# Performance work log

Measured on AMD Instinct MI355X. Metric: run time of the kernel, lower is better.

## Reference

```python
"""One inference step of a chunk-causal hybrid streaming encoder (1 layer), two request groups, shared weights.

Layer (sandwich norm + adaLN conditioning, parallel head groups):
  shift/scale/gate (x2) = silu(c) @ w_ada + b_ada
  h = RMSNorm_pre(x) * (1 + scale1) + shift1
  u = h @ w_in  -> columns [diff q | diff k | diff v | sb q | sb k | sb v]
  mix = concat(differential attention (4 heads, ALiBi, chunk mask), stick-breaking attention (8 heads, strictly causal))
  x = x + gate1 * RMSNorm_post(mix @ w_out)
  x = x + gate2 * RMSNorm_post(relu(h2 @ w_up)^2 @ w_down),  h2 = RMSNorm_pre(x) * (1 + scale2) + shift2

Inputs: x_prompt (BATCH, SEQ, D_MODEL), x_sample (DEC_BATCH, DEC_SEQ, D_MODEL),
  c_prompt (BATCH, D_MODEL), c_sample (DEC_BATCH, D_MODEL),
  cache_diff_k, cache_diff_v (DEPTH, DEC_BATCH, PAST_LEN, DIFF_HEADS, 2*HEAD_DIM),
  cache_sb_k, cache_sb_v (DEPTH, DEC_BATCH, PAST_LEN, SB_HEADS, HEAD_DIM), then weights.
Output tuple:
  (y_prompt (BATCH, SEQ, D_MODEL), y_sample (DEC_BATCH, DEC_SEQ, D_MODEL),
   diff_k_prompt, diff_v_prompt (DEPTH, BATCH, SEQ, DIFF_HEADS, 2*HEAD_DIM),
   sb_k_prompt, sb_v_prompt (DEPTH, BATCH, SEQ, SB_HEADS, HEAD_DIM),
   diff_k_sample, diff_v_sample (DEPTH, DEC_BATCH, DEC_SEQ, DIFF_HEADS, 2*HEAD_DIM),
   sb_k_sample, sb_v_sample (DEPTH, DEC_BATCH, DEC_SEQ, SB_HEADS, HEAD_DIM))
"""
import math
import jax, jax.numpy as jnp
from jax import lax
import numpy as np

D_MODEL = 1024
BATCH = 8
SEQ = 2048
DEPTH = 1
DEC_BATCH = 16
DEC_SEQ = 64
PAST_LEN = 2048

CHUNK = 64
Q_BLOCK = 128
HEAD_DIM = 64
DIFF_HEADS = 4
SB_HEADS = 8
DIFF_WIDTH = DIFF_HEADS * 2 * HEAD_DIM
SB_WIDTH = SB_HEADS * HEAD_DIM
MIX_WIDTH = DIFF_WIDTH + SB_WIDTH
IN_WIDTH = 3 * MIX_WIDTH
D_FF = 4 * D_MODEL
EPS = 1e-6
NEG = -1e30


def rmsnorm(x, g):
    xf = x.astype(jnp.float32)
    y = xf * lax.rsqrt(jnp.mean(xf * xf, axis=-1, keepdims=True) + EPS)
    return (y * g.astype(jnp.float32)).astype(x.dtype)


def alibi_slopes():
    return jnp.asarray(2.0 ** (-8.0 * np.arange(1, DIFF_HEADS + 1) / DIFF_HEADS), dtype=jnp.float32)


def lambda_init(layer):
    return 0.8 - 0.6 * math.exp(-0.3 * layer)


def modulate(c, w_ada, b_ada):
    m = jax.nn.silu(c) @ w_ada + b_ada
    return jnp.split(m[:, None, :], 6, axis=-1)


def split_proj(u):
    b, t, _ = u.shape
    cuts = [DIFF_WIDTH, 2 * DIFF_WIDTH, 3 * DIFF_WIDTH, 3 * DIFF_WIDTH + SB_WIDTH, 3 * DIFF_WIDTH + 2 * SB_WIDTH]
    qd, kd, vd, qs, ks, vs = jnp.split(u, cuts, axis=-1)
    qd = qd.reshape(b, t, DIFF_HEADS, 2, HEAD_DIM)
    kd = kd.reshape(b, t, DIFF_HEADS, 2 * HEAD_DIM)
    vd = vd.reshape(b, t, DIFF_HEADS, 2 * HEAD_DIM)
    qs = qs.reshape(b, t, SB_HEADS, HEAD_DIM)
    ks = ks.reshape(b, t, SB_HEADS, HEAD_DIM)
    vs = vs.reshape(b, t, SB_HEADS, HEAD_DIM)
    return qd, kd, vd, qs, ks, vs


def mix_queries(qd, qs, q_pos, kd, vd, ks, vs, k_pos, lam, subln_g, lam_init):
    '''Both head groups for a block of queries against all given keys.
    qd (B,Tq,Hd,2,d), qs (B,Tq,Hs,d), kd/vd (B,Tk,Hd,2d), ks/vs (B,Tk,Hs,d). Returns (B,Tq,MIX_WIDTH) f32.'''
    f32 = jnp.float32
    b, tk = kd.shape[0], kd.shape[1]
    tq = qd.shape[1]
    scale = HEAD_DIM ** -0.5
    kd2 = kd.reshape(b, tk, DIFF_HEADS, 2, HEAD_DIM)
    s = jnp.einsum('bqhmd,bkhmd->bhmqk', qd.astype(f32), kd2.astype(f32)) * scale
    dist = jnp.abs(q_pos[:, None] - k_pos[None, :]).astype(f32)
    s = s - alibi_slopes()[None, :, None, None, None] * dist
    visible = (k_pos[None, :] // CHUNK) <= (q_pos[:, None] // CHUNK)
    p = jax.nn.softmax(jnp.where(visible, s, NEG), axis=-1)
    a = p[:, :, 0] - lam * p[:, :, 1]
    od = jnp.einsum('bhqk,bkhe->bqhe', a, vd.astype(f32))
    od = rmsnorm(od, subln_g) * (1.0 - lam_init)
    z = jnp.einsum('bqhd,bkhd->bhqk', qs.astype(f32), ks.astype(f32)) * scale
    earlier = k_pos[None, :] < q_pos[:, None]
    log_keep = jnp.where(earlier, jax.nn.log_sigmoid(-z), 0.0)
    between = lax.cumsum(log_keep, axis=3, reverse=True) - log_keep
    w = jnp.where(earlier, jnp.exp(jax.nn.log_sigmoid(z) + between), 0.0)
    osb = jnp.einsum('bhqk,bkhd->bqhd', w, vs.astype(f32))
    return jnp.concatenate([od.reshape(b, tq, DIFF_WIDTH), osb.reshape(b, tq, SB_WIDTH)], axis=-1)


def prompt_mix(qd, kd, vd, qs, ks, vs, lam, subln_g, lam_init):
    b, s = qd.shape[0], qd.shape[1]
    nblk = s // Q_BLOCK
    k_pos = jnp.arange(s)
    qd_blocks = qd.reshape(b, nblk, Q_BLOCK, DIFF_HEADS, 2, HEAD_DIM).swapaxes(0, 1)
    qs_blocks = qs.reshape(b, nblk, Q_BLOCK, SB_HEADS, HEAD_DIM).swapaxes(0, 1)

    def blk(args):
        i, qd_b, qs_b = args
        q_pos = i * Q_BLOCK + jnp.arange(Q_BLOCK)
        return mix_queries(qd_b, qs_b, q_pos, kd, vd, ks, vs, k_pos, lam, subln_g, lam_init)

    out = lax.map(blk, (jnp.arange(nblk), qd_blocks, qs_blocks))
    return out.swapaxes(0, 1).reshape(b, s, MIX_WIDTH)


def sample_mix(qd, kd, vd, qs, ks, vs, ck_d, cv_d, ck_s, cv_s, lam, subln_g, lam_init):
    past, t = ck_d.shape[1], qd.shape[1]
    q_pos = past + jnp.arange(t)
    k_pos = jnp.arange(past + t)
    kd_all = jnp.concatenate([ck_d.astype(kd.dtype), kd], axis=1)
    vd_all = jnp.concatenate([cv_d.astype(vd.dtype), vd], axis=1)
    ks_all = jnp.concatenate([ck_s.astype(ks.dtype), ks], axis=1)
    vs_all = jnp.concatenate([cv_s.astype(vs.dtype), vs], axis=1)
    return mix_queries(qd, qs, q_pos, kd_all, vd_all, ks_all, vs_all, k_pos, lam, subln_g, lam_init)


def pre(x, g, shift, scale):
    return rmsnorm(x, g) * (1.0 + scale) + shift


def post_add(x, y, g, gate):
    return x + gate * rmsnorm(y, g)


def ffn(h, w_up, w_down):
    return jnp.square(jax.nn.relu(h @ w_up)) @ w_down


def setup_inputs(seed: int = 0) -> dict:
    key = jax.random.key(seed)
    ks = jax.random.split(key, 24)
    f32 = jnp.float32
    nrm = lambda k, shape, s: jax.random.normal(k, shape, f32) * s
    gain = lambda k, shape: 1.0 + 0.1 * jax.random.normal(k, shape, f32)
    return {
        'x_prompt': nrm(ks[0], (BATCH, SEQ, D_MODEL), 1.0),
        'x_sample': nrm(ks[1], (DEC_BATCH, DEC_SEQ, D_MODEL), 1.0),
        'c_prompt': nrm(ks[2], (BATCH, D_MODEL), 1.0),
        'c_sample': nrm(ks[3], (DEC_BATCH, D_MODEL), 1.0),
        'cache_diff_k': nrm(ks[4], (DEPTH, DEC_BATCH, PAST_LEN, DIFF_HEADS, 2 * HEAD_DIM), 1.0),
        'cache_diff_v': nrm(ks[5], (DEPTH, DEC_BATCH, PAST_LEN, DIFF_HEADS, 2 * HEAD_DIM), 1.0),
        'cache_sb_k': nrm(ks[6], (DEPTH, DEC_BATCH, PAST_LEN, SB_HEADS, HEAD_DIM), 1.0),
        'cache_sb_v': nrm(ks[7], (DEPTH, DEC_BATCH, PAST_LEN, SB_HEADS, HEAD_DIM), 1.0),
        'w_ada': nrm(ks[8], (DEPTH, D_MODEL, 6 * D_MODEL), 0.2 * D_MODEL ** -0.5),
        'b_ada': nrm(ks[9], (DEPTH, 6 * D_MODEL), 0.02),
        'g_pre_mix': gain(ks[10], (DEPTH, D_MODEL)),
        'g_post_mix': gain(ks[11], (DEPTH, D_MODEL)),
        'w_in': nrm(ks[12], (DEPTH, D_MODEL, IN_WIDTH), D_MODEL ** -0.5),
        'lambda_q1': nrm(ks[13], (DEPTH, HEAD_DIM), 0.1),
        'lambda_k1': nrm(ks[14], (DEPTH, HEAD_DIM), 0.1),
        'lambda_q2': nrm(ks[15], (DEPTH, HEAD_DIM), 0.1),
        'lambda_k2': nrm(ks[16], (DEPTH, HEAD_DIM), 0.1),
        'diff_subln_g': gain(ks[17], (DEPTH, 2 * HEAD_DIM)),
        'w_out': nrm(ks[18], (DEPTH, MIX_WIDTH, D_MODEL), MIX_WIDTH ** -0.5),
        'g_pre_ffn': gain(ks[19], (DEPTH, D_MODEL)),
        'g_post_ffn': gain(ks[20], (DEPTH, D_MODEL)),
        'w_up': nrm(ks[21], (DEPTH, D_MODEL, D_FF), D_MODEL ** -0.5),
        'w_down': nrm(ks[22], (DEPTH, D_FF, D_MODEL), D_FF ** -0.5),
    }


def reference(x_prompt, x_sample, c_prompt, c_sample, cache_diff_k, cache_diff_v, cache_sb_k, cache_sb_v,
              w_ada, b_ada, g_pre_mix, g_post_mix, w_in, lambda_q1, lambda_k1, lambda_q2, lambda_k2,
              diff_subln_g, w_out, g_pre_ffn, g_post_ffn, w_up, w_down):
    hp, hs = x_prompt, x_sample
    dkp, dvp, skp, svp, dks, dvs, sks, svs = [], [], [], [], [], [], [], []
    for l in range(DEPTH):
        lam_init = lambda_init(l)
        f32 = jnp.float32
        lam = (jnp.exp(jnp.sum(lambda_q1[l].astype(f32) * lambda_k1[l].astype(f32)))
               - jnp.exp(jnp.sum(lambda_q2[l].astype(f32) * lambda_k2[l].astype(f32))) + lam_init)
        sh1p, sc1p, ga1p, sh2p, sc2p, ga2p = modulate(c_prompt, w_ada[l], b_ada[l])
        sh1s, sc1s, ga1s, sh2s, sc2s, ga2s = modulate(c_sample, w_ada[l], b_ada[l])
        qd, kd, vd, qs, ks_, vs = split_proj(pre(hp, g_pre_mix[l], sh1p, sc1p) @ w_in[l])
        mix_p = prompt_mix(qd, kd, vd, qs, ks_, vs, lam, diff_subln_g[l], lam_init).astype(hp.dtype)
        hp = post_add(hp, mix_p @ w_out[l], g_post_mix[l], ga1p)
        hp = post_add(hp, ffn(pre(hp, g_pre_ffn[l], sh2p, sc2p), w_up[l], w_down[l]), g_post_ffn[l], ga2p)
        dkp.append(kd); dvp.append(vd); skp.append(ks_); svp.append(vs)
        qd, kd, vd, qs, ks_, vs = split_proj(pre(hs, g_pre_mix[l], sh1s, sc1s) @ w_in[l])
        mix_s = sample_mix(qd, kd, vd, qs, ks_, vs, cache_diff_k[l], cache_diff_v[l], cache_sb_k[l], cache_sb_v[l],
                           lam, diff_subln_g[l], lam_init).astype(hs.dtype)
        hs = post_add(hs, mix_s @ w_out[l], g_post_mix[l], ga1s)
        hs = post_add(hs, ffn(pre(hs, g_pre_ffn[l], sh2s, sc2s), w_up[l], w_down[l]), g_post_ffn[l], ga2s)
        dks.append(kd); dvs.append(vd); sks.append(ks_); svs.append(vs)
    diff_k_prompt = jnp.stack(dkp)
    diff_v_prompt = jnp.stack(dvp)
    sb_k_prompt = jnp.stack(skp)
    sb_v_prompt = jnp.stack(svp)
    diff_k_sample = jnp.stack(dks)
    diff_v_sample = jnp.stack(dvs)
    sb_k_sample = jnp.stack(sks)
    sb_v_sample = jnp.stack(svs)
    return (hp, hs, diff_k_prompt, diff_v_prompt, sb_k_prompt, sb_v_prompt,
            diff_k_sample, diff_v_sample, sb_k_sample, sb_v_sample)
```

## Files before the change

kernel.hip:

```cpp
#include <hip/hip_runtime.h>
#include <hip/hip_cooperative_groups.h>
#include <cstdio>
#include <cstdint>
namespace cg = cooperative_groups;
namespace pg8 {
#define PG8_LAS __attribute__((address_space(3)))
typedef unsigned short bf16_t;
typedef short bf16x8 __attribute__((ext_vector_type(8)));
typedef float f32x4 __attribute__((ext_vector_type(4)));
typedef unsigned u32x4 __attribute__((ext_vector_type(4)));
constexpr int BM = 256, BK = 64, HALF = 128, HTB = HALF * BK * 2  , STAGE_BYTES = 8 * HTB, NXCD = 8, WGM = 8;

__host__ __device__ __forceinline__ int lds_byte(int r, int c) { const int st = (r >> 4) * 2 + (c >> 5), rr = r & 15, cc = c & 31, ob = rr * 64 + cc * 2; return st * 1024 + (ob ^ (((ob >> 9) & 1) << 5)); }
__host__ __device__ __forceinline__ void stage_rc(int b, int& R, int& C) { const int st = b / 1024, sb = b % 1024, swz = sb ^ (((sb >> 9) & 1) << 5); R = (st >> 1) * 16 + swz / 64; C = (st & 1) * 32 + (swz % 64) / 2; }
__host__ __device__ __forceinline__ int perm32(int rho) { const int n = rho >> 4, i = rho & 15; return 8 * (i >> 2) + 4 * n + (i & 3); }

struct Unit { int pm, pn; };
struct Gemm { const bf16_t* A; const bf16_t* Bt; int M, N, K; };

struct StaticOrder {
    int nM, nN, nwg, G, c;
    __host__ __device__ void init(int M, int N, int G_, int c_) { nM = M / BM; nN = N / BM; nwg = nM * nN; G = G_; c = c_; }
    __host__ __device__ bool next(int i, Unit& u) const {
        const long L = (long)i * G + c; if (L >= nwg) return false;
        int wgid = (int)L; { const int q = nwg / NXCD, r = nwg % NXCD, xcd = wgid % NXCD, off = wgid / NXCD; wgid = (xcd < r ? xcd * (q + 1) : r * (q + 1) + (xcd - r) * q) + off; }
        const int nig = WGM * nN, gid = wgid / nig, fm = gid * WGM, gsz = (nM - fm) < WGM ? (nM - fm) : WGM;
        u.pm = fm + ((wgid % nig) % gsz); u.pn = (wgid % nig) / gsz; return true;
    }
    __device__ __forceinline__ void a_ready(const Unit&) const {}
    __device__ __forceinline__ void done(const Unit&) const {}
};

__device__ __forceinline__ unsigned cvt_pk_bf16(float lo, float hi) { unsigned r; asm volatile("v_cvt_pk_bf16_f32 %0, %1, %2" : "=v"(r) : "v"(lo), "v"(hi)); return r; }
typedef float f32x2 __attribute__((ext_vector_type(2)));
__device__ __forceinline__ f32x2 gelu_pk(f32x2 v) {
    const f32x2 av = __builtin_elementwise_abs(v), d = av * 0.2316418882f + 1.0f;
    f32x2 t; t.x = __builtin_amdgcn_rcpf(d.x); t.y = __builtin_amdgcn_rcpf(d.y);
    f32x2 q = t * 0.5307027145f + (-0.7265760135f); q = q * t + 0.7107068705f; q = q * t + (-0.142248368f); q = q * t + 0.127414796f; q = q * t;
    const f32x2 s = (v * v) * (-0.72134752044f);
    f32x2 e; e.x = __builtin_amdgcn_exp2f(s.x); e.y = __builtin_amdgcn_exp2f(s.y);
    const f32x2 m = v * (q * e), r = v - m;
    f32x2 o; o.x = v.x < 0.f ? m.x : r.x; o.y = v.y < 0.f ? m.y : r.y; return o;
}

template <int ACT  > struct EpiBf16 {
    static constexpr bool PERM = true, AFTER_DRAIN = false; static_assert(ACT == 0 || ACT == 1, "EpiBf16: ACT is 0 (none) or 1 (gelu_pk)");
    bf16_t* O; int ldc; const float* bias; int split_cols; size_t split_stride; float scale0;
    __device__ __forceinline__ void operator()(const f32x4 (&acc)[2][2][4][2], const Unit& u, int wr, int wc, int fr, int fq) const {
        const int row0 = u.pm * BM + wr * 64 + fr; int colt = u.pn * BM; bf16_t* base = O;
        float sc = 1.f; if (split_cols) { const int t = colt / split_cols; base += (size_t)t * split_stride; colt -= t * split_cols; if (t == 0) sc = scale0; }
        const int col0 = colt + wc * 32 + 8 * fq, bcol0 = u.pn * BM + wc * 32 + 8 * fq;
        f32x4 bv[2][2];
#pragma unroll
        for (int bj = 0; bj < 2; ++bj)
#pragma unroll
            for (int n = 0; n < 2; ++n) bv[bj][n] = bias ? *(const f32x4*)(bias + bcol0 + bj * HALF + 4 * n) : (f32x4){0.f, 0.f, 0.f, 0.f};
#pragma unroll
        for (int ai = 0; ai < 2; ++ai)
#pragma unroll
            for (int m = 0; m < 4; ++m) { bf16_t* rowp = base + (size_t)(row0 + ai * HALF + m * 16) * ldc + col0;
#pragma unroll
                for (int bj = 0; bj < 2; ++bj) { f32x4 v0 = acc[ai][bj][m][0] + bv[bj][0], v1 = acc[ai][bj][m][1] + bv[bj][1];
                    if (ACT == 1) { f32x2 a = gelu_pk((f32x2){v0[0], v0[1]}), b = gelu_pk((f32x2){v0[2], v0[3]}), c = gelu_pk((f32x2){v1[0], v1[1]}), d = gelu_pk((f32x2){v1[2], v1[3]});
                        v0 = (f32x4){a.x, a.y, b.x, b.y}; v1 = (f32x4){c.x, c.y, d.x, d.y}; }
                    v0 = v0 * sc; v1 = v1 * sc; u32x4 w; w.x = cvt_pk_bf16(v0[0], v0[1]); w.y = cvt_pk_bf16(v0[2], v0[3]); w.z = cvt_pk_bf16(v1[0], v1[1]); w.w = cvt_pk_bf16(v1[2], v1[3]);
                    *(u32x4*)(rowp + bj * HALF) = w; } }
    }
};

template <class Epi, class Sched, bool ALIGN_EPI = false, bool SP2 = false>
__device__ __forceinline__ void gemm_phase(PG8_LAS unsigned char* lds, const Gemm g, const Sched& S, const Epi& E) {
    const int tid = threadIdx.x, wid = __builtin_amdgcn_readfirstlane(tid >> 6), lane = tid & 63, wr = wid >> 2, wc = wid & 3, fr = lane & 15, fq = lane >> 4;
    const int K = g.K, nt = K / BK;
    unsigned voffA[2], voffB[2];
#pragma unroll
    for (int i = 0; i < 2; ++i) { int R, C; stage_rc(tid * 16 + i * 8192, R, C); const int Rb = Epi::PERM ? ((R & ~31) + perm32(R & 31)) : R;
        voffA[i] = (unsigned)(R * K + C) * 2u; voffB[i] = (unsigned)(Rb * K + C) * 2u; }
    const size_t kstep = (size_t)(BK * 2);
    const size_t hstep = (size_t)HALF * K * 2;
    const size_t tstep = 2 * hstep;
    const unsigned ldsw = (unsigned)wid * 1024u;
    const int aoff = lds_byte(wr * 64 + fr, fq * 8), boff = lds_byte(wc * 32 + fr, fq * 8);
#define PG8_SA(b, h) (((b) * 2 + (h)) * HTB)
#define PG8_SB(b, h) ((4 + (b) * 2 + (h)) * HTB)
#define PG8_STAGE(bufoff, gbase, voff) do { _Pragma("unroll") for (int _i = 0; _i < 2; ++_i) \
        __builtin_amdgcn_global_load_lds((const unsigned*)((const char*)(gbase) + (voff)[_i]), (PG8_LAS unsigned*)(lds + (bufoff) + ldsw + _i * 8192), 16, 0, 0); } while (0)
#define PG8_LDA(dst, b, h) do { _Pragma("unroll") for (int m = 0; m < 4; ++m) _Pragma("unroll") for (int k = 0; k < 2; ++k) dst[m][k] = *(const PG8_LAS bf16x8*)(lds + PG8_SA(b, h) + aoff + m * 2048 + k * 1024); } while (0)
#define PG8_LDB(dst, b, h) do { _Pragma("unroll") for (int n = 0; n < 2; ++n) _Pragma("unroll") for (int k = 0; k < 2; ++k) dst[n][k] = *(const PG8_LAS bf16x8*)(lds + PG8_SB(b, h) + boff + n * 2048 + k * 1024); } while (0)
#define PG8_MMA(ai, bj, At, Bt) do { __builtin_amdgcn_s_setprio(1); _Pragma("unroll") for (int m = 0; m < 4; ++m) _Pragma("unroll") for (int n = 0; n < 2; ++n) _Pragma("unroll") for (int k = 0; k < 2; ++k) \
        acc[ai][bj][m][n] = __builtin_amdgcn_mfma_f32_16x16x32_bf16(Bt[n][k], At[m][k], acc[ai][bj][m][n], 0, 0, 0); __builtin_amdgcn_s_setprio(0); } while (0)
#define PG8_WAIT_V(n) asm volatile("s_waitcnt vmcnt(" #n ")" ::: "memory")
#define PG8_WAIT_L(n) asm volatile("s_waitcnt lgkmcnt(" #n ")" ::: "memory")
#define PG8_BAR __builtin_amdgcn_s_barrier()
#define PG8_SCHED __builtin_amdgcn_sched_barrier(0)
    Unit cur, nxt; int ui = 0;
    if (!S.next(0, cur)) return;
    f32x4 acc[2][2][4][2];
#pragma unroll
    for (int a = 0; a < 2; ++a)
#pragma unroll
        for (int b = 0; b < 2; ++b)
#pragma unroll
            for (int m = 0; m < 4; ++m)
#pragma unroll
                for (int n = 0; n < 2; ++n) acc[a][b][m][n] = (f32x4){0.f, 0.f, 0.f, 0.f};
    bf16x8 At[4][2], B0[2][2], B1[2][2];
    const char* cA = (const char*)g.A + (size_t)cur.pm * tstep; const char* cB = (const char*)g.Bt + (size_t)cur.pn * tstep;
    S.a_ready(cur);
    if constexpr (SP2) {
        PG8_STAGE(PG8_SB(0, 0), cB, voffB); PG8_STAGE(PG8_SB(0, 1), cB + hstep, voffB); PG8_STAGE(PG8_SA(0, 0), cA, voffA); PG8_STAGE(PG8_SA(0, 1), cA + hstep, voffA);
        if (wr == 1) PG8_BAR;
        PG8_WAIT_V(2); PG8_BAR;
        PG8_STAGE(PG8_SB(1, 0), cB + kstep, voffB); PG8_STAGE(PG8_SA(1, 0), cA + kstep, voffA); PG8_STAGE(PG8_SB(1, 1), cB + hstep + kstep, voffB);
        PG8_WAIT_V(6); PG8_BAR;
    } else {
        PG8_STAGE(PG8_SB(0, 0), cB, voffB); PG8_STAGE(PG8_SA(0, 0), cA, voffA); PG8_STAGE(PG8_SB(0, 1), cB + hstep, voffB); PG8_STAGE(PG8_SA(0, 1), cA + hstep, voffA);
        if (wr == 1) PG8_BAR;
        PG8_WAIT_V(4); PG8_BAR;
        PG8_STAGE(PG8_SB(1, 0), cB + kstep, voffB); PG8_STAGE(PG8_SA(1, 0), cA + kstep, voffA); PG8_STAGE(PG8_SB(1, 1), cB + hstep + kstep, voffB);
        PG8_WAIT_V(6); PG8_BAR;
    }
    for (;;) {
        const bool has_next = S.next(ui + 1, nxt);
        const char* nA = has_next ? (const char*)g.A + (size_t)nxt.pm * tstep : cA; const char* nB = has_next ? (const char*)g.Bt + (size_t)nxt.pn * tstep : cB;
        for (int t = 0; t < nt; t += 2) {
            const bool last = (t == nt - 2);
            const char* a1 = cA + (size_t)(t + 1) * kstep;
            const char* a2 = last ? nA : cA + (size_t)(t + 2) * kstep; const char* b2 = last ? nB : cB + (size_t)(t + 2) * kstep;
            const char* a3 = a2 + kstep; const char* b3 = b2 + kstep;
            if (last && has_next) S.a_ready(nxt);
            if constexpr (SP2) {
            PG8_LDB(B0, 0, 0); PG8_LDB(B1, 0, 1); PG8_SCHED; PG8_LDA(At, 0, 0); PG8_STAGE(PG8_SA(1, 1), a1 + hstep, voffA);
            PG8_WAIT_V(8); PG8_WAIT_L(0); PG8_BAR; PG8_MMA(0, 0, At, B0); PG8_MMA(0, 1, At, B1); PG8_BAR; PG8_SCHED;
            PG8_LDA(At, 0, 1); PG8_STAGE(PG8_SB(0, 0), b2, voffB); PG8_STAGE(PG8_SB(0, 1), b2 + hstep, voffB); PG8_STAGE(PG8_SA(0, 0), a2, voffA);
            PG8_WAIT_V(8); PG8_WAIT_L(0); PG8_BAR; PG8_MMA(1, 0, At, B0); PG8_MMA(1, 1, At, B1); PG8_BAR; PG8_SCHED;
            PG8_LDB(B0, 1, 0); PG8_LDB(B1, 1, 1); PG8_SCHED; PG8_LDA(At, 1, 0); PG8_STAGE(PG8_SA(0, 1), a2 + hstep, voffA);
            PG8_WAIT_V(8); PG8_WAIT_L(0); PG8_BAR; PG8_MMA(0, 0, At, B0); PG8_MMA(0, 1, At, B1); PG8_BAR; PG8_SCHED;
            PG8_LDA(At, 1, 1); PG8_STAGE(PG8_SB(1, 0), b3, voffB); PG8_STAGE(PG8_SB(1, 1), b3 + hstep, voffB); PG8_STAGE(PG8_SA(1, 0), a3, voffA);
            PG8_WAIT_V(8); PG8_WAIT_L(0); PG8_BAR; PG8_MMA(1, 0, At, B0); PG8_MMA(1, 1, At, B1); PG8_BAR; PG8_SCHED;
            } else {
            PG8_LDB(B0, 0, 0); PG8_SCHED; PG8_LDA(At, 0, 0); PG8_STAGE(PG8_SA(1, 1), a1 + hstep, voffA);
            PG8_WAIT_L(8); PG8_BAR; PG8_WAIT_L(0); PG8_MMA(0, 0, At, B0); PG8_BAR; PG8_SCHED;
            PG8_LDB(B1, 0, 1); PG8_STAGE(PG8_SB(0, 0), b2, voffB);
            PG8_BAR; PG8_WAIT_L(0); PG8_MMA(0, 1, At, B1); PG8_BAR;
            PG8_LDA(At, 0, 1); PG8_STAGE(PG8_SA(0, 0), a2, voffA);
            PG8_BAR; PG8_WAIT_L(0); PG8_MMA(1, 0, At, B0); PG8_BAR; PG8_SCHED;
            PG8_STAGE(PG8_SB(0, 1), b2 + hstep, voffB);
            PG8_WAIT_V(6); PG8_BAR; PG8_MMA(1, 1, At, B1); PG8_BAR;
            PG8_LDB(B0, 1, 0); PG8_SCHED; PG8_LDA(At, 1, 0); PG8_STAGE(PG8_SA(0, 1), a2 + hstep, voffA);
            PG8_WAIT_L(8); PG8_BAR; PG8_WAIT_L(0); PG8_MMA(0, 0, At, B0); PG8_BAR; PG8_SCHED;
            PG8_LDB(B1, 1, 1); PG8_STAGE(PG8_SB(1, 0), b3, voffB);
            PG8_BAR; PG8_WAIT_L(0); PG8_MMA(0, 1, At, B1); PG8_BAR;
            PG8_LDA(At, 1, 1); PG8_STAGE(PG8_SA(1, 0), a3, voffA);
            PG8_BAR; PG8_WAIT_L(0); PG8_MMA(1, 0, At, B0); PG8_BAR; PG8_SCHED;
            PG8_STAGE(PG8_SB(1, 1), b3 + hstep, voffB);
            PG8_WAIT_V(6); PG8_BAR; PG8_MMA(1, 1, At, B1); PG8_BAR;
            }
        }
        if constexpr (ALIGN_EPI) { if (wr == 0) PG8_BAR; }
        if constexpr (!Epi::AFTER_DRAIN) { E(acc, cur, wr, wc, fr, fq); S.done(cur); }
        if (!has_next) break;
#pragma unroll
        for (int a = 0; a < 2; ++a)
#pragma unroll
            for (int b = 0; b < 2; ++b)
#pragma unroll
                for (int m = 0; m < 4; ++m)
#pragma unroll
                    for (int n = 0; n < 2; ++n) acc[a][b][m][n] = (f32x4){0.f, 0.f, 0.f, 0.f};
        cur = nxt; cA = nA; cB = nB; ++ui;
        if constexpr (ALIGN_EPI) { if (wr == 1) PG8_BAR; }
    }
    PG8_WAIT_V(0);
    if constexpr (!ALIGN_EPI) { if (wr == 0) PG8_BAR; }
    PG8_BAR;
    if constexpr (Epi::AFTER_DRAIN) { E.fused(acc, cur, wr, wc, fr, fq, lds, wid, lane); S.done(cur); }
#undef PG8_SA
#undef PG8_SB
#undef PG8_STAGE
#undef PG8_LDA
#undef PG8_LDB
#undef PG8_MMA
#undef PG8_WAIT_V
#undef PG8_WAIT_L
#undef PG8_BAR
#undef PG8_SCHED
}
}

#ifndef REP_ATT
#define REP_ATT 1
#endif
#ifndef REP_GEMM
#define REP_GEMM 1
#endif
#ifndef REP_ROW
#define REP_ROW 1
#endif
#ifndef REP_SYNC
#define REP_SYNC 0
#endif
#ifndef REP_P0
#define REP_P0 1
#endif
constexpr int DM = 1024, NB = 8, SEQ = 2048, DB = 16, DSEQ = 64, PAST = 2048;
constexpr int MP = NB * SEQ, MS = DB * DSEQ, MT = MP + MS;
constexpr int NIN = 3072, DFF = 4096, NMOD = 6 * DM;
constexpr float EPS = 1e-6f;
constexpr float LOG2E = 1.4426950408889634f;
constexpr size_t O_KVP = (size_t)MT * DM;
constexpr size_t KVP_SZ = (size_t)MP * 512;
constexpr size_t O_KVS = O_KVP + 4 * KVP_SZ;
constexpr size_t KVS_SZ = (size_t)MS * 512;
constexpr size_t MiB = 1u << 20;
constexpr size_t WS_CTL = 0, WS_MOD = 1 * MiB, WS_WIN = 2 * MiB, WS_WOUT = 8 * MiB, WS_WUP = 10 * MiB, WS_WDN = 18 * MiB;
constexpr size_t WS_XN = 26 * MiB, WS_U = 60 * MiB, WS_MIX = 162 * MiB, WS_HB = 60 * MiB, WS_Y = 196 * MiB, WS_END = 264 * MiB;
static_assert(WS_XN + (size_t)MT * DM * 2 <= WS_U && WS_U + (size_t)MT * NIN * 2 <= WS_MIX && WS_MIX + (size_t)MT * DM * 2 <= WS_Y && WS_HB + (size_t)MT * DFF * 2 <= WS_Y && WS_Y + (size_t)MT * DM * 4 <= WS_END, "ws map");
constexpr int LDS_BYTES = 131072 + 1024;
constexpr int LDS_MISC = 131072;
constexpr int CW_BAR = 4096;
constexpr size_t CTL_ZERO_BYTES = 65536;

#define LAS __attribute__((address_space(3)))
#define DI __device__ __forceinline__
typedef unsigned short bf16_t;
typedef short bf16x8 __attribute__((ext_vector_type(8)));
typedef short s16x4 __attribute__((ext_vector_type(4)));
typedef float f32x4 __attribute__((ext_vector_type(4)));
typedef float f32x16 __attribute__((ext_vector_type(16)));
typedef unsigned u32x4 __attribute__((ext_vector_type(4)));
typedef unsigned u32x2 __attribute__((ext_vector_type(2)));
typedef float f32x2_t __attribute__((ext_vector_type(2)));
typedef __bf16 bf16x2_t __attribute__((ext_vector_type(2)));
DI unsigned cvtpk(float lo, float hi) { f32x2_t v = {lo, hi}; bf16x2_t b = __builtin_convertvector(v, bf16x2_t); return __builtin_bit_cast(unsigned, b); }
#define LDS_WAIT() asm volatile("s_waitcnt lgkmcnt(0)" ::: "memory")

namespace pg8 {
struct EpiQKV {
    static constexpr bool PERM = true, AFTER_DRAIN = false;
    bf16_t* U; float* out;
    __device__ __forceinline__ void operator()(const f32x4 (&acc)[2][2][4][2], const Unit& u, int wr, int wc, int fr, int fq) const {
        const int sec = u.pn >> 1;
        const bool kv = (sec == 1) || (sec == 2) || (sec == 4) || (sec == 5);
        const int kvi = (sec == 1) ? 0 : (sec == 2) ? 1 : (sec == 4) ? 2 : 3;
        const bool prompt = u.pm < (MP / BM);
        float* fbase = prompt ? out + O_KVP + (size_t)kvi * KVP_SZ : out + O_KVS + (size_t)kvi * KVS_SZ - (size_t)MP * 512;
        const int row0 = u.pm * BM + wr * 64 + fr, col0 = u.pn * BM + wc * 32 + 8 * fq, colsec = col0 - sec * 512;
#pragma unroll
        for (int ai = 0; ai < 2; ++ai)
#pragma unroll
            for (int m = 0; m < 4; ++m) { const int row = row0 + ai * HALF + m * 16;
#pragma unroll
                for (int bj = 0; bj < 2; ++bj) { const f32x4 v0 = acc[ai][bj][m][0], v1 = acc[ai][bj][m][1];
                    u32x4 w; w.x = cvt_pk_bf16(v0[0], v0[1]); w.y = cvt_pk_bf16(v0[2], v0[3]); w.z = cvt_pk_bf16(v1[0], v1[1]); w.w = cvt_pk_bf16(v1[2], v1[3]);
                    *(u32x4*)(U + (size_t)row * NIN + col0 + bj * HALF) = w;
                    if (kv) { float* d = fbase + (size_t)row * 512 + colsec + bj * HALF; *(f32x4*)d = v0; *(f32x4*)(d + 4) = v1; } } }
    }
};
struct EpiF32 {
    static constexpr bool PERM = true, AFTER_DRAIN = false;
    float* Y; int ldc;
    __device__ __forceinline__ void operator()(const f32x4 (&acc)[2][2][4][2], const Unit& u, int wr, int wc, int fr, int fq) const {
        const int row0 = u.pm * BM + wr * 64 + fr, col0 = u.pn * BM + wc * 32 + 8 * fq;
#pragma unroll
        for (int ai = 0; ai < 2; ++ai)
#pragma unroll
            for (int m = 0; m < 4; ++m) { float* rowp = Y + (size_t)(row0 + ai * HALF + m * 16) * ldc + col0;
#pragma unroll
                for (int bj = 0; bj < 2; ++bj) { *(f32x4*)(rowp + bj * HALF) = acc[ai][bj][m][0]; *(f32x4*)(rowp + bj * HALF + 4) = acc[ai][bj][m][1]; } }
    }
};
struct EpiRelu2 {
    static constexpr bool PERM = true, AFTER_DRAIN = false;
    bf16_t* O; int ldc;
    __device__ __forceinline__ void operator()(const f32x4 (&acc)[2][2][4][2], const Unit& u, int wr, int wc, int fr, int fq) const {
        const int row0 = u.pm * BM + wr * 64 + fr, col0 = u.pn * BM + wc * 32 + 8 * fq;
#pragma unroll
        for (int ai = 0; ai < 2; ++ai)
#pragma unroll
            for (int m = 0; m < 4; ++m) { bf16_t* rowp = O + (size_t)(row0 + ai * HALF + m * 16) * ldc + col0;
#pragma unroll
                for (int bj = 0; bj < 2; ++bj) { f32x4 v0 = acc[ai][bj][m][0], v1 = acc[ai][bj][m][1];
                    v0 = __builtin_elementwise_max(v0, (f32x4){0.f, 0.f, 0.f, 0.f}); v1 = __builtin_elementwise_max(v1, (f32x4){0.f, 0.f, 0.f, 0.f}); v0 = v0 * v0; v1 = v1 * v1;
                    u32x4 w; w.x = cvt_pk_bf16(v0[0], v0[1]); w.y = cvt_pk_bf16(v0[2], v0[3]); w.z = cvt_pk_bf16(v1[0], v1[1]); w.w = cvt_pk_bf16(v1[2], v1[3]);
                    *(u32x4*)(rowp + bj * HALF) = w; } }
    }
};
}

DI float wave_sum(float v) {
#pragma unroll
    for (int o = 1; o < 64; o <<= 1) v += __shfl_xor(v, o);
    return v;
}
DI unsigned f2bf(float f) { unsigned u = __builtin_bit_cast(unsigned, f); return (u + 0x7fffu + ((u >> 16) & 1u)) >> 16; }
DI unsigned pk2(float lo, float hi) { return f2bf(lo) | (f2bf(hi) << 16); }
DI float xswap_add(float v) { auto rr = __builtin_amdgcn_permlane32_swap(__float_as_uint(v), __float_as_uint(v), false, false); return __uint_as_float(rr[0]) + __uint_as_float(rr[1]); }
DI float xswap_max(float v) { auto rr = __builtin_amdgcn_permlane32_swap(__float_as_uint(v), __float_as_uint(v), false, false); return fmaxf(__uint_as_float(rr[0]), __uint_as_float(rr[1])); }

DI void p0_transpose_item(const float* W, int K, int N, bf16_t* WT, LAS float* scr, int item, int lane) {
    const int nblk = N / 32, kb = item / nblk, nb = item % nblk, k0 = 64 * kb, n0 = 32 * nb;
#pragma unroll 8
    for (int i = 0; i < 32; ++i) { const int kk = 2 * i + (lane >> 5); scr[kk * 33 + (lane & 31)] = W[(size_t)(k0 + kk) * N + n0 + (lane & 31)]; }
    LDS_WAIT();
    const int c = lane & 7;
#pragma unroll
    for (int j = 0; j < 4; ++j) { const int n = (lane >> 3) + 8 * j; const LAS float* s = scr + (8 * c) * 33 + n;
        u32x4 o; o.x = pk2(s[0 * 33], s[1 * 33]); o.y = pk2(s[2 * 33], s[3 * 33]); o.z = pk2(s[4 * 33], s[5 * 33]); o.w = pk2(s[6 * 33], s[7 * 33]);
        *(u32x4*)(WT + (size_t)(n0 + n) * K + k0 + 8 * c) = o; }
    LDS_WAIT();
}
DI void p0_modulate_block(const float* cp, const float* cs, const float* w_ada, const float* b_ada, float* mod, LAS unsigned char* lds, int item, int tid, int lane, int wave) {
    LAS float* scr = (LAS float*)(lds + wave * 16384);
    LAS float* red = (LAS float*)(lds + wave * 16384 + 12288);
    for (int e = lane; e < 24 * 128; e += 64) { const int bi = e >> 7, j = e & 127;
        const float v = (bi < 8) ? cp[bi * DM + 128 * wave + j] : cs[(bi - 8) * DM + 128 * wave + j];
        scr[e] = v / (1.f + __expf(-v)); }
    LDS_WAIT();
    const int kh = lane >> 5;
    const float* wp = w_ada + (size_t)(128 * wave + 64 * kh) * NMOD + item * 32 + (lane & 31);
    float acc[24];
#pragma unroll
    for (int bi = 0; bi < 24; ++bi) acc[bi] = 0.f;
#pragma unroll 4
    for (int j4 = 0; j4 < 16; ++j4) {
        float wv[4];
#pragma unroll
        for (int q = 0; q < 4; ++q) wv[q] = wp[(size_t)(4 * j4 + q) * NMOD];
#pragma unroll
        for (int bi = 0; bi < 24; ++bi) { const f32x4 sv = *(const LAS f32x4*)(scr + bi * 128 + 64 * kh + 4 * j4); acc[bi] += (sv.x * wv[0] + sv.y * wv[1]) + (sv.z * wv[2] + sv.w * wv[3]); }
    }
#pragma unroll
    for (int bi = 0; bi < 24; ++bi) acc[bi] += __shfl_xor(acc[bi], 32);
    if (lane < 32) {
#pragma unroll
        for (int bi = 0; bi < 24; ++bi) red[bi * 32 + lane] = acc[bi]; }
    __syncthreads();
    for (int e = tid; e < 24 * 32; e += 512) { float sum = 0.f;
#pragma unroll
        for (int w8 = 0; w8 < 8; ++w8) sum += ((const LAS float*)(lds + w8 * 16384 + 12288))[e];
        const int c = item * 32 + (e & 31); mod[(e >> 5) * NMOD + c] = sum + b_ada[c]; }
    __syncthreads();
}

DI int row_bi(int row) { return row < MP ? (row >> 11) : 8 + ((row - MP) >> 6); }
DI void p1_row(const float* xrow, const float* mod, const float* g, bf16_t* orow, int bi, int lane) {
    const f32x4* xr = (const f32x4*)xrow + lane; f32x4 v[4]; float s = 0.f;
#pragma unroll
    for (int j = 0; j < 4; ++j) { v[j] = xr[64 * j]; s += (v[j].x * v[j].x + v[j].y * v[j].y) + (v[j].z * v[j].z + v[j].w * v[j].w); }
    const float r = rsqrtf(wave_sum(s) * (1.f / DM) + EPS);
    const f32x4* gg = (const f32x4*)g + lane; const f32x4* sh = (const f32x4*)(mod + (size_t)bi * NMOD) + lane; const f32x4* sc = (const f32x4*)(mod + (size_t)bi * NMOD + DM) + lane;
    u32x2* o8 = (u32x2*)orow + lane;
#pragma unroll
    for (int j = 0; j < 4; ++j) { const f32x4 h = v[j] * r * gg[64 * j] * (sc[64 * j] + 1.f) + sh[64 * j]; u32x2 w; w.x = cvtpk(h.x, h.y); w.y = cvtpk(h.z, h.w); o8[64 * j] = w; }
}
DI void p5_row(const float* xrow, const float* yrow, const float* mod, const float* gpost, const float* gpre2, float* outrow, bf16_t* xnrow, int bi, int lane) {
    const f32x4* xr = (const f32x4*)xrow + lane; const f32x4* yr = (const f32x4*)yrow + lane; f32x4 y[4], x1[4]; float s = 0.f;
#pragma unroll
    for (int j = 0; j < 4; ++j) { y[j] = yr[64 * j]; s += (y[j].x * y[j].x + y[j].y * y[j].y) + (y[j].z * y[j].z + y[j].w * y[j].w); }
    const float r1 = rsqrtf(wave_sum(s) * (1.f / DM) + EPS);
    const float* mb = mod + (size_t)bi * NMOD;
    const f32x4* gp = (const f32x4*)gpost + lane; const f32x4* ga = (const f32x4*)(mb + 2 * DM) + lane;
    float s2 = 0.f; f32x4* orow = (f32x4*)outrow + lane;
#pragma unroll
    for (int j = 0; j < 4; ++j) { x1[j] = xr[64 * j] + ga[64 * j] * (y[j] * r1 * gp[64 * j]); orow[64 * j] = x1[j];
        s2 += (x1[j].x * x1[j].x + x1[j].y * x1[j].y) + (x1[j].z * x1[j].z + x1[j].w * x1[j].w); }
    const float r2 = rsqrtf(wave_sum(s2) * (1.f / DM) + EPS);
    const f32x4* g2 = (const f32x4*)gpre2 + lane; const f32x4* sh = (const f32x4*)(mb + 3 * DM) + lane; const f32x4* sc = (const f32x4*)(mb + 4 * DM) + lane;
    u32x2* o8 = (u32x2*)xnrow + lane;
#pragma unroll
    for (int j = 0; j < 4; ++j) { const f32x4 h = x1[j] * r2 * g2[64 * j] * (sc[64 * j] + 1.f) + sh[64 * j]; u32x2 w; w.x = cvtpk(h.x, h.y); w.y = cvtpk(h.z, h.w); o8[64 * j] = w; }
}
DI void p8_row(const float* yrow, const float* mod, const float* gpost, float* outrow, int bi, int lane) {
    const f32x4* yr = (const f32x4*)yrow + lane; f32x4 y[4]; float s = 0.f;
#pragma unroll
    for (int j = 0; j < 4; ++j) { y[j] = yr[64 * j]; s += (y[j].x * y[j].x + y[j].y * y[j].y) + (y[j].z * y[j].z + y[j].w * y[j].w); }
    const float r1 = rsqrtf(wave_sum(s) * (1.f / DM) + EPS);
    const f32x4* gp = (const f32x4*)gpost + lane; const f32x4* ga = (const f32x4*)(mod + (size_t)bi * NMOD + 5 * DM) + lane; f32x4* orow = (f32x4*)outrow + lane;
#pragma unroll
    for (int j = 0; j < 4; ++j) orow[64 * j] = orow[64 * j] + ga[64 * j] * (y[j] * r1 * gp[64 * j]);
}

namespace att {
#define MFMA32(a, b, c) __builtin_amdgcn_mfma_f32_32x32x16_bf16((a), (b), (c), 0, 0, 0)
typedef short v4i16_t __attribute__((ext_vector_type(4)));
DI unsigned off_b(unsigned row, unsigned ch) { return 256u * row + 16u * (ch ^ (((row & 3u) << 2) | ((row >> 2) & 3u))); }
DI s16x4 trr(const LAS char* p) { return __builtin_bit_cast(s16x4, __builtin_amdgcn_ds_read_tr16_b64_v4i16((LAS v4i16_t*)p)); }
DI bf16x8 cat8(s16x4 lo, s16x4 hi) { return (bf16x8){lo[0], lo[1], lo[2], lo[3], hi[0], hi[1], hi[2], hi[3]}; }
template <int S> DI bf16x8 pack8(const f32x16& x) { u32x4 p; p[0] = cvtpk(x[8 * S], x[8 * S + 1]); p[1] = cvtpk(x[8 * S + 2], x[8 * S + 3]); p[2] = cvtpk(x[8 * S + 4], x[8 * S + 5]); p[3] = cvtpk(x[8 * S + 6], x[8 * S + 7]); return __builtin_bit_cast(bf16x8, p); }
DI u32x4 cvt8(u32x4 a, u32x4 b) {
    u32x4 o; o.x = cvtpk(__uint_as_float(a.x), __uint_as_float(a.y)); o.y = cvtpk(__uint_as_float(a.z), __uint_as_float(a.w));
    o.z = cvtpk(__uint_as_float(b.x), __uint_as_float(b.y)); o.w = cvtpk(__uint_as_float(b.z), __uint_as_float(b.w)); return o; }

struct Ctx {
    const bf16_t* U; bf16_t* MIX;
    const float *cdk, *cdv, *csk, *csv;
    const float* subg; float lam;
};

DI void diff_unit(const Ctx& C, LAS char* lds, bool sample, int b, int hh, int u) {
    int tid_ = threadIdx.x; asm volatile("" : "+v"(tid_));
    const int tid = tid_, lane = tid & 63, r = lane & 31, h = lane >> 5, w = __builtin_amdgcn_readfirstlane(tid >> 6);
    const int qblk = w >> 1, map = w & 1;
    const bool active = sample ? (w < 4) : true;
    const int ncache = sample ? 32 : 0;
    const int tokbase = sample ? MP + b * DSEQ : b * SEQ;
    const int cbase = b * PAST;
    const int Tmax = sample ? 32 : 2 * u + 1;
    const int qrel = sample ? 32 * qblk : 128 * u + 32 * qblk;
    const int Tw = sample ? 32 : (qrel >> 6);
    const int qpos = (sample ? PAST : 0) + qrel + r;
    const int qrow = tokbase + (active ? qrel : 0) + r;
    bf16x8 qf[4];
#pragma unroll
    for (int ds = 0; ds < 4; ++ds) qf[ds] = *(const bf16x8*)(C.U + (size_t)qrow * NIN + hh * 128 + map * 64 + 16 * ds + 8 * h);
    unsigned kaddr[4];
    { const unsigned x = ((r & 3u) << 2) | ((r >> 2) & 3u);
#pragma unroll
      for (int ds = 0; ds < 4; ++ds) kaddr[ds] = 256u * r + 16u * ((unsigned)(2 * (4 * map + ds) + h) ^ x); }
    unsigned vaddr[2][4];
    { const unsigned blk = (lane >> 4) & 1, q = (lane & 15) >> 2, p = lane & 3;
#pragma unroll
      for (int t = 0; t < 2; ++t)
#pragma unroll
          for (int c = 0; c < 4; ++c) vaddr[t][c] = off_b(8 * t + 4 * h + q, 4 * c + 2 * blk + (p >> 1)) + 8 * (p & 1); }
    const int srow = tid >> 4, sch = tid & 15;
    const unsigned sdst0 = off_b(srow, sch), sdst1 = off_b(srow + 32, sch);
    u32x4 st[4];
    auto issue = [&](int t, int isv) {
        if (t < ncache) {
            const float* src = isv ? C.cdv : C.cdk;
            const size_t o0 = (size_t)(cbase + 64 * t + srow) * 512 + hh * 128 + sch * 8, o1 = o0 + (size_t)32 * 512;
            st[0] = *(const u32x4*)(src + o0); st[1] = *(const u32x4*)(src + o0 + 4); st[2] = *(const u32x4*)(src + o1); st[3] = *(const u32x4*)(src + o1 + 4);
        } else {
            const bf16_t* g0 = C.U + (size_t)(tokbase + 64 * (t - ncache) + srow) * NIN + hh * 128 + sch * 8 + (isv ? 1024 : 512);
            st[0] = *(const u32x4*)g0; st[1] = *(const u32x4*)(g0 + (size_t)32 * NIN);
        }
    };
    auto commit = [&](int t, int buf, int isv) {
        LAS char* img = lds + buf * 32768 + (isv ? 16384 : 0);
        if (t < ncache) { *(LAS u32x4*)(img + sdst0) = cvt8(st[0], st[1]); *(LAS u32x4*)(img + sdst1) = cvt8(st[2], st[3]); }
        else { *(LAS u32x4*)(img + sdst0) = st[0]; *(LAS u32x4*)(img + sdst1) = st[1]; }
    };
    const float slope = __builtin_amdgcn_exp2f(-2.f * (float)(hh + 1));
    const float c1 = 0.125f * LOG2E, sl2 = slope * LOG2E;
    f32x16 o[4];
#pragma unroll
    for (int dt = 0; dt < 4; ++dt)
#pragma unroll
        for (int i = 0; i < 16; ++i) o[dt][i] = 0.f;
    float mrun = -1e30f, lrun = 0.f;

    issue(Tmax, 0); commit(Tmax, 0, 0); issue(Tmax, 1); commit(Tmax, 0, 1); __syncthreads();
    int cur = 0;
    for (int t = Tmax; t >= 0; --t) {
        const bool comp = active && t <= Tw;
        const LAS char* kimg = lds + cur * 32768; const LAS char* vimg = kimg + 16384;
        bf16x8 P[4];
        if (t > 0) issue(t - 1, 0);
        if (comp) {
            f32x16 s0, s1;
#pragma unroll
            for (int i = 0; i < 16; ++i) { s0[i] = 0.f; s1[i] = 0.f; }
#pragma unroll
            for (int ds = 0; ds < 4; ++ds) {
                const bf16x8 k0 = *(const LAS bf16x8*)(kimg + kaddr[ds]); const bf16x8 k1 = *(const LAS bf16x8*)(kimg + kaddr[ds] + 8192);
                s0 = MFMA32(k0, qf[ds], s0); s1 = MFMA32(k1, qf[ds], s1); }
            const float d0 = (float)(qpos - 64 * t - 4 * h);
            float mx = -1e30f;
#pragma unroll
            for (int i = 0; i < 16; ++i) { const float ci = (float)((i & 3) + 8 * (i >> 2));
                s0[i] = s0[i] * c1 - sl2 * fabsf(d0 - ci); s1[i] = s1[i] * c1 - sl2 * fabsf(d0 - 32.f - ci);
                mx = fmaxf(mx, fmaxf(s0[i], s1[i])); }
            mx = xswap_max(mx);
            const float mnew = fmaxf(mrun, mx);
            if (__any(mnew > mrun)) { const float alpha = __builtin_amdgcn_exp2f(mrun - mnew); lrun *= alpha; mrun = mnew;
#pragma unroll
                for (int dt = 0; dt < 4; ++dt)
#pragma unroll
                    for (int i = 0; i < 16; ++i) o[dt][i] *= alpha; }
            float ps = 0.f;
#pragma unroll
            for (int i = 0; i < 16; ++i) { s0[i] = __builtin_amdgcn_exp2f(s0[i] - mrun); s1[i] = __builtin_amdgcn_exp2f(s1[i] - mrun); ps += s0[i] + s1[i]; }
            lrun += ps;
            P[0] = pack8<0>(s0); P[1] = pack8<1>(s0); P[2] = pack8<0>(s1); P[3] = pack8<1>(s1);
        }
        if (t > 0) { commit(t - 1, cur ^ 1, 0); issue(t - 1, 1); }
        if (comp) {
#pragma unroll
            for (int dt = 0; dt < 4; ++dt)
#pragma unroll
                for (int ks = 0; ks < 4; ++ks) { const s16x4 lo = trr(vimg + vaddr[0][dt] + 4096 * ks), hi = trr(vimg + vaddr[1][dt] + 4096 * ks);
                    o[dt] = MFMA32(cat8(lo, hi), P[ks], o[dt]); }
        }
        if (t > 0) commit(t - 1, cur ^ 1, 1);
        __syncthreads();
        cur ^= 1;
    }
    const float inv = 1.f / xswap_add(lrun);
    LAS float* X = (LAS float*)(lds + (w >> 1) * 16384);
    if (active && map == 1) { const float f = C.lam * inv;
#pragma unroll
        for (int dt = 0; dt < 4; ++dt)
#pragma unroll
            for (int i = 0; i < 16; ++i) X[(dt * 16 + i) * 64 + lane] = o[dt][i] * f; }
    __syncthreads();
    if (active && map == 0) { float ss = 0.f;
#pragma unroll
        for (int dt = 0; dt < 4; ++dt)
#pragma unroll
            for (int i = 0; i < 16; ++i) { const float v = o[dt][i] * inv - X[(dt * 16 + i) * 64 + lane]; o[dt][i] = v; ss += v * v; }
        ss = xswap_add(ss);
        const float rn = rsqrtf(ss * (1.f / 128.f) + EPS) * 0.8f;
        bf16_t* orow = C.MIX + (size_t)qrow * DM + hh * 128;
#pragma unroll
        for (int dt = 0; dt < 4; ++dt)
#pragma unroll
            for (int g = 0; g < 4; ++g) { const int d = 32 * dt + 8 * g + 4 * h; const f32x4 gg = *(const f32x4*)(C.subg + d);
                u32x2 wv; wv.x = cvtpk(o[dt][4 * g] * rn * gg.x, o[dt][4 * g + 1] * rn * gg.y); wv.y = cvtpk(o[dt][4 * g + 2] * rn * gg.z, o[dt][4 * g + 3] * rn * gg.w);
                *(u32x2*)(orow + d) = wv; } }
    __syncthreads();
}

constexpr float SB_THR = -200.f;
DI void sb_unit(const Ctx& C, LAS char* lds, bool sample, int b, int hh, int qb) {
    int tid_ = threadIdx.x; asm volatile("" : "+v"(tid_));
    const int tid = tid_, lane = tid & 63, r = lane & 31, h = lane >> 5, w = __builtin_amdgcn_readfirstlane(tid >> 6);
    const bool active = sample ? (w < 2) : true;
    const int ncache = sample ? 32 : 0;
    const int tokbase = sample ? MP + b * DSEQ : b * SEQ;
    const int cbase = b * PAST;
    const int Tmax = sample ? 32 : 4 * qb + 3;
    const int qrel = sample ? 32 * w : 256 * qb + 32 * w;
    const int Tw = sample ? 32 : (qrel >> 6);
    const int qi = (qrel & 63) + r;
    const int qrow = tokbase + (active ? qrel : 0) + r;
    LAS unsigned* flags = (LAS unsigned*)(lds + 32768);
    bf16x8 qf[4];
#pragma unroll
    for (int ds = 0; ds < 4; ++ds) qf[ds] = *(const bf16x8*)(C.U + (size_t)qrow * NIN + 1536 + hh * 64 + 16 * ds + 8 * h);
    unsigned kaddr[4];
    { const unsigned x = ((r & 3u) << 2) | ((r >> 2) & 3u);
#pragma unroll
      for (int ds = 0; ds < 4; ++ds) kaddr[ds] = 256u * r + 16u * ((unsigned)(2 * ds + h) ^ x); }
    unsigned vaddr[2][2];
    { const unsigned blk = (lane >> 4) & 1, q = (lane & 15) >> 2, p = lane & 3;
#pragma unroll
      for (int t = 0; t < 2; ++t)
#pragma unroll
          for (int c = 0; c < 2; ++c) vaddr[t][c] = off_b(8 * t + 4 * h + q, 4 * (c + 2) + 2 * blk + (p >> 1)) + 8 * (p & 1); }
    bf16x8 tri[2];
#pragma unroll
    for (int s = 0; s < 2; ++s)
#pragma unroll
        for (int j = 0; j < 8; ++j) tri[s][j] = ((16 * s + 8 * (j >> 2) + 4 * h + (j & 3)) > r) ? (short)0x3F80 : (short)0;
    const int srow = tid >> 4, sch = tid & 15;
    const unsigned sdst0 = off_b(srow, sch), sdst1 = off_b(srow + 32, sch);
    const int scol = (sch < 8) ? (2048 + hh * 64 + sch * 8) : (2560 + hh * 64 + (sch - 8) * 8);
    const float* csrc = (sch < 8) ? C.csk : C.csv;
    u32x4 st[4];
    auto issue = [&](int t) {
        if (t < ncache) {
            const size_t o0 = (size_t)(cbase + 64 * t + srow) * 512 + hh * 64 + (sch & 7) * 8, o1 = o0 + (size_t)32 * 512;
            st[0] = *(const u32x4*)(csrc + o0); st[1] = *(const u32x4*)(csrc + o0 + 4); st[2] = *(const u32x4*)(csrc + o1); st[3] = *(const u32x4*)(csrc + o1 + 4);
        } else {
            const bf16_t* g0 = C.U + (size_t)(tokbase + 64 * (t - ncache) + srow) * NIN + scol;
            st[0] = *(const u32x4*)g0; st[1] = *(const u32x4*)(g0 + (size_t)32 * NIN);
        }
    };
    auto commit = [&](int t, int buf) {
        LAS char* img = lds + buf * 16384;
        if (t < ncache) { *(LAS u32x4*)(img + sdst0) = cvt8(st[0], st[1]); *(LAS u32x4*)(img + sdst1) = cvt8(st[2], st[3]); }
        else { *(LAS u32x4*)(img + sdst0) = st[0]; *(LAS u32x4*)(img + sdst1) = st[1]; }
    };
    const float c1 = 0.125f * LOG2E;
    f32x16 o[2];
#pragma unroll
    for (int dt = 0; dt < 2; ++dt)
#pragma unroll
        for (int i = 0; i < 16; ++i) o[dt][i] = 0.f;
    float R = 0.f;

    issue(Tmax); commit(Tmax, 0); __syncthreads();
    int cur = 0;
    for (int t = Tmax; t >= 0; --t) {
        if (t > 0) issue(t - 1);
        unsigned done = active ? 0u : 1u;
        if (active && t <= Tw) {
            const LAS char* img = lds + cur * 16384;
            const bool diag = (t == Tw);
            bf16x8 P[4];
            float carry = R;
            float tsum = 0.f;
#define SB_HALF(KT) { \
                f32x16 z; _Pragma("unroll") for (int i = 0; i < 16; ++i) z[i] = 0.f; \
                _Pragma("unroll") for (int ds = 0; ds < 4; ++ds) { const bf16x8 kf = *(const LAS bf16x8*)(img + kaddr[ds] + 8192 * (KT)); z = MFMA32(kf, qf[ds], z); } \
                f32x16 ln, hi_f; float sm = 0.f; \
                _Pragma("unroll") for (int i = 0; i < 16; ++i) { const float z2 = z[i] * c1; const float e = __builtin_amdgcn_exp2f(-fabsf(z2)); \
                    const float sp = fmaxf(z2, 0.f) + __builtin_amdgcn_logf(1.f + e); \
                    const bool earlier = !diag || ((32 * (KT) + (i & 3) + 8 * (i >> 2) + 4 * h) < qi); \
                    ln[i] = earlier ? -sp : 0.f; z[i] = earlier ? (z2 - sp) : -1e30f; sm += ln[i]; } \
                sm = xswap_add(sm); \
                u32x4 ph0, ph1, pl0, pl1; \
                _Pragma("unroll") for (int k2 = 0; k2 < 4; ++k2) { \
                    const unsigned a = cvtpk(ln[2 * k2], ln[2 * k2 + 1]); ph0[k2] = a; pl0[k2] = cvtpk(ln[2 * k2] - __uint_as_float(a << 16), ln[2 * k2 + 1] - __uint_as_float(a & 0xffff0000u)); \
                    const unsigned bq = cvtpk(ln[8 + 2 * k2], ln[9 + 2 * k2]); ph1[k2] = bq; pl1[k2] = cvtpk(ln[8 + 2 * k2] - __uint_as_float(bq << 16), ln[9 + 2 * k2] - __uint_as_float(bq & 0xffff0000u)); } \
                f32x16 bt; _Pragma("unroll") for (int i = 0; i < 16; ++i) bt[i] = carry; \
                bt = MFMA32(tri[0], __builtin_bit_cast(bf16x8, ph0), bt); bt = MFMA32(tri[1], __builtin_bit_cast(bf16x8, ph1), bt); \
                bt = MFMA32(tri[0], __builtin_bit_cast(bf16x8, pl0), bt); bt = MFMA32(tri[1], __builtin_bit_cast(bf16x8, pl1), bt); \
                _Pragma("unroll") for (int i = 0; i < 16; ++i) z[i] = __builtin_amdgcn_exp2f(z[i] + bt[i]); \
                P[2 * (KT)] = pack8<0>(z); P[2 * (KT) + 1] = pack8<1>(z); \
                carry += sm; tsum += sm; }
            SB_HALF(1)
            SB_HALF(0)
#undef SB_HALF
            R += tsum;
#pragma unroll
            for (int dt = 0; dt < 2; ++dt)
#pragma unroll
                for (int ks = 0; ks < 4; ++ks) { const s16x4 lo = trr(img + vaddr[0][dt] + 4096 * ks), hi = trr(img + vaddr[1][dt] + 4096 * ks);
                    o[dt] = MFMA32(cat8(lo, hi), P[ks], o[dt]); }
            done = __all(R < SB_THR) ? 1u : 0u;
        }
        if (lane == 0) flags[(cur << 3) + w] = done;
        if (t > 0) commit(t - 1, cur ^ 1);
        __syncthreads();
        bool alld = true;
#pragma unroll
        for (int k = 0; k < 8; ++k) alld = alld && (flags[(cur << 3) + k] != 0u);
        cur ^= 1;
        if (alld) break;
    }
    if (active) {
        bf16_t* orow = C.MIX + (size_t)qrow * DM + 512 + hh * 64;
#pragma unroll
        for (int dt = 0; dt < 2; ++dt)
#pragma unroll
            for (int g = 0; g < 4; ++g) { const int d = 32 * dt + 8 * g + 4 * h;
                u32x2 wv; wv.x = cvtpk(o[dt][4 * g], o[dt][4 * g + 1]); wv.y = cvtpk(o[dt][4 * g + 2], o[dt][4 * g + 3]);
                *(u32x2*)(orow + d) = wv; }
    }
    __syncthreads();
}
constexpr int N_DS = 64, N_DP = 512, N_SP = 512, N_SS = 128, N_UNITS = N_DS + N_DP + N_SP + N_SS;
}

#define XB_TMO      128
#define XB_XCNT(j)  (256  + 64 * (j))
#define XB_XSUB(j)  (1280 + 64 * (j))
#define XB_XGEN(j)  (2304 + 64 * (j))
#define XB_TOP      3328
#define XB_TOPGEN   3392
#define XCD_BAR_WORDS 3456
#define XB_SPIN_CAP (1u << 18)

__device__ __forceinline__ unsigned xb_ld(unsigned* p)              { return __hip_atomic_load(p, __ATOMIC_RELAXED, __HIP_MEMORY_SCOPE_AGENT); }
__device__ __forceinline__ unsigned xb_add(unsigned* p, unsigned v) { return __hip_atomic_fetch_add(p, v, __ATOMIC_RELAXED, __HIP_MEMORY_SCOPE_AGENT); }
__device__ __forceinline__ unsigned xb_xcc_id() { return (unsigned)__builtin_amdgcn_s_getreg((3 << 11) | 20) & 0xFu; }
#define XB_SPIN(cond, bar) do { unsigned _sp = 0; while (cond) { __builtin_amdgcn_s_sleep(1); \
    if ((++_sp & 255u) == 0u) { if (xb_ld(&(bar)[XB_TMO])) break; if (_sp > XB_SPIN_CAP) { atomicAdd(&(bar)[XB_TMO], 1u); break; } } } } while (0)

struct XcdBarrier {
    unsigned* bar; unsigned x;
    volatile LAS unsigned* st;
};

__device__ __forceinline__ XcdBarrier xcd_barrier_post(unsigned* bar, volatile LAS unsigned* st) {
    XcdBarrier b; b.bar = bar; b.x = xb_xcc_id(); b.st = st;
    if (threadIdx.x == 0) (void)xb_add(&bar[XB_XCNT(b.x)], 1u);
    return b;
}
__device__ __forceinline__ void xcd_barrier_complete(unsigned* bar, unsigned x, unsigned& nloc, unsigned& nx) {
    const unsigned G = gridDim.x * gridDim.y * gridDim.z;
    unsigned sum, cnt, mine, sp = 0u;
    for (;;) {
        sum = 0u; cnt = 0u; mine = 0u;
#pragma unroll
        for (unsigned j = 0; j < 16; ++j) { const unsigned c = xb_ld(&bar[XB_XCNT(j)]); sum += c; cnt += (c > 0u) ? 1u : 0u; mine = (j == x) ? c : mine; }
        if (sum == G) break;
        __builtin_amdgcn_s_sleep(1);
        if ((++sp & 255u) == 0u) { if (xb_ld(&bar[XB_TMO])) break; if (sp > XB_SPIN_CAP) { atomicAdd(&bar[XB_TMO], 1u); break; } }
    }
    nloc = mine > 0u ? mine : 1u; nx = cnt > 0u ? cnt : 1u;
}

__device__ __forceinline__ void xcd_barrier(const XcdBarrier& b) {
    asm volatile("s_waitcnt vmcnt(0)" ::: "memory");
    __syncthreads();
    if (threadIdx.x == 0) {
        unsigned* bar = b.bar;
        __builtin_amdgcn_s_waitcnt(0);
        unsigned nloc = b.st[0], nx = b.st[1];
        if (nloc == 0u) { xcd_barrier_complete(bar, b.x, nloc, nx); b.st[0] = nloc; b.st[1] = nx; }
        const unsigned old = xb_add(&bar[XB_XSUB(b.x)], 1u);
        const unsigned gen = old / nloc;
        if (old + 1u == (gen + 1u) * nloc) {
            __builtin_amdgcn_fence(__ATOMIC_RELEASE, "agent");
            asm volatile("s_waitcnt vmcnt(0)" ::: "memory");
            const unsigned og = xb_add(&bar[XB_TOP], 1u);
            const unsigned tg = og / nx;
            if (og + 1u == (tg + 1u) * nx) xb_add(&bar[XB_TOPGEN], 1u);
            else XB_SPIN(xb_ld(&bar[XB_TOPGEN]) == tg, bar);
            __builtin_amdgcn_fence(__ATOMIC_ACQUIRE, "agent");
            xb_add(&bar[XB_XGEN(b.x)], 1u);
            asm volatile("s_waitcnt vmcnt(0)" ::: "memory");
        } else {
            XB_SPIN(xb_ld(&bar[XB_XGEN(b.x)]) == gen, bar);
            __builtin_amdgcn_fence(__ATOMIC_ACQUIRE, "agent");
            asm volatile("s_waitcnt vmcnt(0)" ::: "memory");
        }
    }
    __syncthreads();
}

struct Params { const float* in[23]; float* out; unsigned char* ws; };

__global__ void __launch_bounds__(512, 2) fwd_megakernel(Params p) {
    extern __shared__ __attribute__((aligned(16))) unsigned char lds_raw[];
    cg::grid_group grid = cg::this_grid();
    LAS unsigned char* lds = (LAS unsigned char*)lds_raw;
    const int tid = threadIdx.x, lane = tid & 63, wave = __builtin_amdgcn_readfirstlane(tid >> 6);
    const int G = gridDim.x, NGW = G * 8, gw = wave * G + (int)blockIdx.x;
    unsigned char* ws = p.ws;
    unsigned* ctl = (unsigned*)(ws + WS_CTL);
    float* mod = (float*)(ws + WS_MOD);
    bf16_t* Win_t = (bf16_t*)(ws + WS_WIN); bf16_t* Wout_t = (bf16_t*)(ws + WS_WOUT); bf16_t* Wup_t = (bf16_t*)(ws + WS_WUP); bf16_t* Wdn_t = (bf16_t*)(ws + WS_WDN);
    bf16_t* XN = (bf16_t*)(ws + WS_XN); bf16_t* U = (bf16_t*)(ws + WS_U); bf16_t* MIX = (bf16_t*)(ws + WS_MIX); bf16_t* HB = (bf16_t*)(ws + WS_HB);
    float* Y = (float*)(ws + WS_Y);
    const float* xp = p.in[0]; const float* xs = p.in[1];
    volatile LAS unsigned* bst = (volatile LAS unsigned*)(lds + LDS_MISC + 32);
    if (tid < 2) bst[tid] = 0u;
    __syncthreads();
    XcdBarrier bar = xcd_barrier_post(ctl + CW_BAR, bst);

    {
        if (blockIdx.x == 0 && tid < 8) ctl[tid] = 0u;
        LAS float* scr = (LAS float*)(lds + wave * 16384);
        constexpr int I_MOD = NMOD / 32, I_IN = (DM / 64) * (NIN / 32), I_OUT = (DM / 64) * (DM / 32), I_UP = (DM / 64) * (DFF / 32), I_DN = (DFF / 64) * (DM / 32);
        constexpr int NITEMS = I_IN + I_OUT + I_UP + I_DN;
        for (int rep = 0; rep < REP_P0; ++rep) {
        for (int it = (int)blockIdx.x; it < I_MOD; it += G) p0_modulate_block(p.in[2], p.in[3], p.in[8], p.in[9], mod, lds, it, tid, lane, wave);
        for (int it = gw; it < NITEMS; it += NGW) {
            int r = it;
            if (r < I_IN) { p0_transpose_item(p.in[12], DM, NIN, Win_t, scr, r, lane); continue; } r -= I_IN;
            if (r < I_OUT) { p0_transpose_item(p.in[18], DM, DM, Wout_t, scr, r, lane); continue; } r -= I_OUT;
            if (r < I_UP) { p0_transpose_item(p.in[21], DM, DFF, Wup_t, scr, r, lane); continue; } r -= I_UP;
            p0_transpose_item(p.in[22], DFF, DM, Wdn_t, scr, r, lane);
        }
        }
    }
    grid.sync();
    for (int rep = 0; rep < REP_SYNC; ++rep) xcd_barrier(bar);
    for (int rep = 0; rep < REP_ROW; ++rep)
    for (int row = gw; row < MT; row += NGW) {
        const float* xr = row < MP ? xp + (size_t)row * DM : xs + (size_t)(row - MP) * DM;
        p1_row(xr, mod, p.in[10], XN + (size_t)row * DM, row_bi(row), lane);
    }
    xcd_barrier(bar);
    {
        pg8::Gemm g{XN, Win_t, MT, NIN, DM}; pg8::StaticOrder S; S.init(MT, NIN, G, (int)blockIdx.x);
        pg8::EpiQKV E{U, p.out};
        pg8::gemm_phase<pg8::EpiQKV, pg8::StaticOrder, true, true>(lds, g, S, E);
#if REP_GEMM > 1
        __syncthreads(); pg8::gemm_phase<pg8::EpiQKV, pg8::StaticOrder, true, true>(lds, g, S, E);
#endif
    }
    xcd_barrier(bar);
#ifndef NO_ATT
    {
        att::Ctx C; C.U = U; C.MIX = MIX; C.cdk = p.in[4]; C.cdv = p.in[5]; C.csk = p.in[6]; C.csv = p.in[7]; C.subg = p.in[17];
        { const float a = p.in[13][lane] * p.in[14][lane], bq = p.in[15][lane] * p.in[16][lane];
          C.lam = __expf(wave_sum(a)) - __expf(wave_sum(bq)) + 0.2f; }
        LAS unsigned* qword = (LAS unsigned*)(lds + LDS_MISC);
        for (int rep = 0; rep < REP_ATT; ++rep)
        for (;;) {
            if (tid == 0) qword[0] = atomicAdd(ctl + rep, 1u);
            __syncthreads();
            const int idx = (int)qword[0];
            __syncthreads();
            if (idx >= att::N_UNITS) break;
            bool is_diff, sample; int ub, uh, uu;
            if (idx < att::N_DS) { is_diff = true; sample = true; ub = idx >> 2; uh = idx & 3; uu = 0; }
            else if (idx < att::N_DS + att::N_DP) { const int j = idx - att::N_DS; is_diff = true; sample = false; ub = (j & 31) >> 2; uh = j & 3; uu = 15 - (j >> 5); }
            else if (idx < att::N_DS + att::N_DP + att::N_SP) { const int j = idx - att::N_DS - att::N_DP; is_diff = false; sample = false; ub = (j & 63) >> 3; uh = j & 7; uu = 7 - (j >> 6); }
            else { const int j = idx - att::N_DS - att::N_DP - att::N_SP; is_diff = false; sample = true; ub = j >> 3; uh = j & 7; uu = 0; }
            if (is_diff) att::diff_unit(C, (LAS char*)lds, sample, ub, uh, uu);
            else att::sb_unit(C, (LAS char*)lds, sample, ub, uh, uu);
        }
    }
#endif
    xcd_barrier(bar);
    {
        pg8::Gemm g{MIX, Wout_t, MT, DM, DM}; pg8::StaticOrder S; S.init(MT, DM, G, (int)blockIdx.x);
        pg8::EpiF32 E{Y, DM};
        pg8::gemm_phase<pg8::EpiF32, pg8::StaticOrder, true, true>(lds, g, S, E);
#if REP_GEMM > 1
        __syncthreads(); pg8::gemm_phase<pg8::EpiF32, pg8::StaticOrder, true, true>(lds, g, S, E);
#endif
    }
    xcd_barrier(bar);
    for (int rep = 0; rep < REP_ROW; ++rep)
    for (int row = gw; row < MT; row += NGW) {
        const float* xr = row < MP ? xp + (size_t)row * DM : xs + (size_t)(row - MP) * DM;
        p5_row(xr, Y + (size_t)row * DM, mod, p.in[11], p.in[19], p.out + (size_t)row * DM, XN + (size_t)row * DM, row_bi(row), lane);
    }
    xcd_barrier(bar);
    {
        pg8::Gemm g{XN, Wup_t, MT, DFF, DM}; pg8::StaticOrder S; S.init(MT, DFF, G, (int)blockIdx.x);
        pg8::EpiRelu2 E{HB, DFF};
        pg8::gemm_phase<pg8::EpiRelu2, pg8::StaticOrder, true, true>(lds, g, S, E);
#if REP_GEMM > 1
        __syncthreads(); pg8::gemm_phase<pg8::EpiRelu2, pg8::StaticOrder, true, true>(lds, g, S, E);
#endif
    }
    xcd_barrier(bar);
    {
        pg8::Gemm g{HB, Wdn_t, MT, DM, DFF}; pg8::StaticOrder S; S.init(MT, DM, G, (int)blockIdx.x);
        pg8::EpiF32 E{Y, DM};
        pg8::gemm_phase<pg8::EpiF32, pg8::StaticOrder, true, true>(lds, g, S, E);
#if REP_GEMM > 1
        __syncthreads(); pg8::gemm_phase<pg8::EpiF32, pg8::StaticOrder, true, true>(lds, g, S, E);
#endif
    }
    xcd_barrier(bar);
    for (int row = gw; row < MT; row += NGW)
        p8_row(Y + (size_t)row * DM, mod, p.in[20], p.out + (size_t)row * DM, row_bi(row), lane);
}

extern "C" void kernel_launch(void* const* d_in, const int* in_sizes, int n_in, void* d_out, int out_size, void* d_ws, size_t ws_size, hipStream_t stream) {
    static int grid_blocks = 0;
    if (grid_blocks == 0) {
        if (n_in != 23 || ws_size < WS_END) { fprintf(stderr, "kernel_launch: unexpected n_in %d / ws_size %zu\n", n_in, ws_size); grid_blocks = -1; return; }
        int dev = 0, cus = 0, per_cu = 0;
        hipGetDevice(&dev);
        hipDeviceGetAttribute(&cus, hipDeviceAttributeMultiprocessorCount, dev);
        hipFuncSetAttribute((const void*)fwd_megakernel, hipFuncAttributeMaxDynamicSharedMemorySize, LDS_BYTES);
        hipOccupancyMaxActiveBlocksPerMultiprocessor(&per_cu, (const void*)fwd_megakernel, 512, LDS_BYTES);
        (void)hipGetLastError();
        if (per_cu < 1) per_cu = 1;
        grid_blocks = cus * 1;
    }
    if (grid_blocks < 0) return;
    if (hipMemsetAsync((char*)d_ws + WS_CTL, 0, CTL_ZERO_BYTES, stream) != hipSuccess) { fprintf(stderr, "kernel_launch: memset failed\n"); return; }
    Params p{};
    for (int i = 0; i < 23; ++i) p.in[i] = (const float*)d_in[i];
    p.out = (float*)d_out; p.ws = (unsigned char*)d_ws;
    void* args[] = {&p};
    hipError_t e = hipLaunchCooperativeKernel((const void*)fwd_megakernel, dim3(grid_blocks), dim3(512), args, LDS_BYTES, stream);
    if (e != hipSuccess) fprintf(stderr, "cooperative launch failed: %s (grid %d)\n", hipGetErrorString(e), grid_blocks);
}
```

Measured before the change: 958.8 us.

## Split-K the decode-row GEMMs, prefold attention scales, and simplify softmax/sb math

The out-projection and down-projection GEMMs now split the sample (decode) rows into K-slices, written to a new partial workspace and summed inside the following row-norm passes, so the small decode tiles spread across more workgroups. The QKV epilogue now folds the attention scale into the stored q columns. Differential attention seeds the scores with the ALiBi bias before the MFMA, uses an online max relative to zero and treats the diagonal block separately. Stick-breaking attention drops its hi/lo bf16 split of the log terms and lowers its threshold, and one grid.sync is swapped for the XCD barrier. This adds reduction traffic and workspace use, and lowers stick-breaking precision.

```diff
diff --git a/kernel.hip b/kernel.hip
--- a/kernel.hip
+++ b/kernel.hip
@@ -15,17 +15,31 @@
 __host__ __device__ __forceinline__ void stage_rc(int b, int& R, int& C) { const int st = b / 1024, sb = b % 1024, swz = sb ^ (((sb >> 9) & 1) << 5); R = (st >> 1) * 16 + swz / 64; C = (st & 1) * 32 + (swz % 64) / 2; }
 __host__ __device__ __forceinline__ int perm32(int rho) { const int n = rho >> 4, i = rho & 15; return 8 * (i >> 2) + 4 * n + (i & 3); }
 
-struct Unit { int pm, pn; };
+struct Unit { int pm, pn, k0, kn, ks; };
 struct Gemm { const bf16_t* A; const bf16_t* Bt; int M, N, K; };
 
 struct StaticOrder {
-    int nM, nN, nwg, G, c;
-    __host__ __device__ void init(int M, int N, int G_, int c_) { nM = M / BM; nN = N / BM; nwg = nM * nN; G = G_; c = c_; }
+    int nM, nN, nwg, G, c, kt;
+    __host__ __device__ void init(int M, int N, int G_, int c_, int K_) { nM = M / BM; nN = N / BM; nwg = nM * nN; G = G_; c = c_; kt = K_ / BK; }
     __host__ __device__ bool next(int i, Unit& u) const {
         const long L = (long)i * G + c; if (L >= nwg) return false;
         int wgid = (int)L; { const int q = nwg / NXCD, r = nwg % NXCD, xcd = wgid % NXCD, off = wgid / NXCD; wgid = (xcd < r ? xcd * (q + 1) : r * (q + 1) + (xcd - r) * q) + off; }
         const int nig = WGM * nN, gid = wgid / nig, fm = gid * WGM, gsz = (nM - fm) < WGM ? (nM - fm) : WGM;
-        u.pm = fm + ((wgid % nig) % gsz); u.pn = (wgid % nig) / gsz; return true;
+        u.pm = fm + ((wgid % nig) % gsz); u.pn = (wgid % nig) / gsz; u.k0 = 0; u.kn = kt; u.ks = -1; return true;
+    }
+    __device__ __forceinline__ void a_ready(const Unit&) const {}
+    __device__ __forceinline__ void done(const Unit&) const {}
+};
+
+struct SplitOrder {
+    StaticOrder so; int pm0, nN, nsplit, kext, npieces, G, c;
+    __host__ __device__ void init(int M0, int M, int N, int G_, int c_, int K_, int nsplit_) { so.init(M0, N, G_, c_, K_); pm0 = M0 / BM; nN = N / BM; nsplit = nsplit_; kext = K_ / nsplit_; npieces = ((M - M0) / BM) * nN * nsplit_; G = G_; c = c_; }
+    __host__ __device__ bool next(int i, Unit& u) const {
+        if (so.next(i, u)) return true;
+        const int nmine = (so.nwg > c) ? (so.nwg - c + G - 1) / G : 0;
+        const long L = (long)(i - nmine) * G + c; if (L >= npieces) return false;
+        const int tile = (int)L / nsplit, ks = (int)L % nsplit;
+        u.pm = pm0 + tile / nN; u.pn = tile % nN; u.k0 = ks * kext; u.kn = kext / BK; u.ks = ks; return true;
     }
     __device__ __forceinline__ void a_ready(const Unit&) const {}
     __device__ __forceinline__ void done(const Unit&) const {}
@@ -71,7 +85,7 @@
 template <class Epi, class Sched, bool ALIGN_EPI = false, bool SP2 = false>
 __device__ __forceinline__ void gemm_phase(PG8_LAS unsigned char* lds, const Gemm g, const Sched& S, const Epi& E) {
     const int tid = threadIdx.x, wid = __builtin_amdgcn_readfirstlane(tid >> 6), lane = tid & 63, wr = wid >> 2, wc = wid & 3, fr = lane & 15, fq = lane >> 4;
-    const int K = g.K, nt = K / BK;
+    const int K = g.K;
     unsigned voffA[2], voffB[2];
 #pragma unroll
     for (int i = 0; i < 2; ++i) { int R, C; stage_rc(tid * 16 + i * 8192, R, C); const int Rb = Epi::PERM ? ((R & ~31) + perm32(R & 31)) : R;
@@ -105,7 +119,7 @@
 #pragma unroll
                 for (int n = 0; n < 2; ++n) acc[a][b][m][n] = (f32x4){0.f, 0.f, 0.f, 0.f};
     bf16x8 At[4][2], B0[2][2], B1[2][2];
-    const char* cA = (const char*)g.A + (size_t)cur.pm * tstep; const char* cB = (const char*)g.Bt + (size_t)cur.pn * tstep;
+    const char* cA = (const char*)g.A + (size_t)cur.pm * tstep + (size_t)cur.k0 * 2; const char* cB = (const char*)g.Bt + (size_t)cur.pn * tstep + (size_t)cur.k0 * 2;
     S.a_ready(cur);
     if constexpr (SP2) {
         PG8_STAGE(PG8_SB(0, 0), cB, voffB); PG8_STAGE(PG8_SB(0, 1), cB + hstep, voffB); PG8_STAGE(PG8_SA(0, 0), cA, voffA); PG8_STAGE(PG8_SA(0, 1), cA + hstep, voffA);
@@ -122,7 +136,8 @@
     }
     for (;;) {
         const bool has_next = S.next(ui + 1, nxt);
-        const char* nA = has_next ? (const char*)g.A + (size_t)nxt.pm * tstep : cA; const char* nB = has_next ? (const char*)g.Bt + (size_t)nxt.pn * tstep : cB;
+        const char* nA = has_next ? (const char*)g.A + (size_t)nxt.pm * tstep + (size_t)nxt.k0 * 2 : cA; const char* nB = has_next ? (const char*)g.Bt + (size_t)nxt.pn * tstep + (size_t)nxt.k0 * 2 : cB;
+        const int nt = cur.kn;
         for (int t = 0; t < nt; t += 2) {
             const bool last = (t == nt - 2);
             const char* a1 = cA + (size_t)(t + 1) * kstep;
@@ -216,6 +231,8 @@
 constexpr size_t WS_CTL = 0, WS_MOD = 1 * MiB, WS_WIN = 2 * MiB, WS_WOUT = 8 * MiB, WS_WUP = 10 * MiB, WS_WDN = 18 * MiB;
 constexpr size_t WS_XN = 26 * MiB, WS_U = 60 * MiB, WS_MIX = 162 * MiB, WS_HB = 60 * MiB, WS_Y = 196 * MiB, WS_END = 264 * MiB;
 static_assert(WS_XN + (size_t)MT * DM * 2 <= WS_U && WS_U + (size_t)MT * NIN * 2 <= WS_MIX && WS_MIX + (size_t)MT * DM * 2 <= WS_Y && WS_HB + (size_t)MT * DFF * 2 <= WS_Y && WS_Y + (size_t)MT * DM * 4 <= WS_END, "ws map");
+constexpr size_t WS_YP = 264 * MiB, WS_END2 = 328 * MiB;
+constexpr int NSPLIT_O = 8, NSPLIT_D = 16;
 constexpr int LDS_BYTES = 131072 + 1024;
 constexpr int LDS_MISC = 131072;
 constexpr int CW_BAR = 4096;
@@ -244,6 +261,7 @@
         const bool kv = (sec == 1) || (sec == 2) || (sec == 4) || (sec == 5);
         const int kvi = (sec == 1) ? 0 : (sec == 2) ? 1 : (sec == 4) ? 2 : 3;
         const bool prompt = u.pm < (MP / BM);
+        const float qs = (sec == 0 || sec == 3) ? 0.125f * LOG2E : 1.f;
         float* fbase = prompt ? out + O_KVP + (size_t)kvi * KVP_SZ : out + O_KVS + (size_t)kvi * KVS_SZ - (size_t)MP * 512;
         const int row0 = u.pm * BM + wr * 64 + fr, col0 = u.pn * BM + wc * 32 + 8 * fq, colsec = col0 - sec * 512;
 #pragma unroll
@@ -252,20 +270,22 @@
             for (int m = 0; m < 4; ++m) { const int row = row0 + ai * HALF + m * 16;
 #pragma unroll
                 for (int bj = 0; bj < 2; ++bj) { const f32x4 v0 = acc[ai][bj][m][0], v1 = acc[ai][bj][m][1];
-                    u32x4 w; w.x = cvt_pk_bf16(v0[0], v0[1]); w.y = cvt_pk_bf16(v0[2], v0[3]); w.z = cvt_pk_bf16(v1[0], v1[1]); w.w = cvt_pk_bf16(v1[2], v1[3]);
+                    const f32x4 s0 = v0 * qs, s1 = v1 * qs;
+                    u32x4 w; w.x = cvt_pk_bf16(s0[0], s0[1]); w.y = cvt_pk_bf16(s0[2], s0[3]); w.z = cvt_pk_bf16(s1[0], s1[1]); w.w = cvt_pk_bf16(s1[2], s1[3]);
                     *(u32x4*)(U + (size_t)row * NIN + col0 + bj * HALF) = w;
                     if (kv) { float* d = fbase + (size_t)row * 512 + colsec + bj * HALF; *(f32x4*)d = v0; *(f32x4*)(d + 4) = v1; } } }
     }
 };
 struct EpiF32 {
     static constexpr bool PERM = true, AFTER_DRAIN = false;
-    float* Y; int ldc;
+    float* Y; int ldc; float* Ypart;
     __device__ __forceinline__ void operator()(const f32x4 (&acc)[2][2][4][2], const Unit& u, int wr, int wc, int fr, int fq) const {
         const int row0 = u.pm * BM + wr * 64 + fr, col0 = u.pn * BM + wc * 32 + 8 * fq;
+        float* base = (u.ks < 0) ? Y : Ypart + ((size_t)u.ks * MS - MP) * (size_t)ldc;
 #pragma unroll
         for (int ai = 0; ai < 2; ++ai)
 #pragma unroll
-            for (int m = 0; m < 4; ++m) { float* rowp = Y + (size_t)(row0 + ai * HALF + m * 16) * ldc + col0;
+            for (int m = 0; m < 4; ++m) { float* rowp = base + (size_t)(row0 + ai * HALF + m * 16) * ldc + col0;
 #pragma unroll
                 for (int bj = 0; bj < 2; ++bj) { *(f32x4*)(rowp + bj * HALF) = acc[ai][bj][m][0]; *(f32x4*)(rowp + bj * HALF + 4) = acc[ai][bj][m][1]; } }
     }
@@ -354,10 +374,11 @@
 #pragma unroll
     for (int j = 0; j < 4; ++j) { const f32x4 h = v[j] * r * gg[64 * j] * (sc[64 * j] + 1.f) + sh[64 * j]; u32x2 w; w.x = cvtpk(h.x, h.y); w.y = cvtpk(h.z, h.w); o8[64 * j] = w; }
 }
-DI void p5_row(const float* xrow, const float* yrow, const float* mod, const float* gpost, const float* gpre2, float* outrow, bf16_t* xnrow, int bi, int lane) {
+DI void p5_row(const float* xrow, const float* yrow, int nsum, const float* mod, const float* gpost, const float* gpre2, float* outrow, bf16_t* xnrow, int bi, int lane) {
     const f32x4* xr = (const f32x4*)xrow + lane; const f32x4* yr = (const f32x4*)yrow + lane; f32x4 y[4], x1[4]; float s = 0.f;
 #pragma unroll
-    for (int j = 0; j < 4; ++j) { y[j] = yr[64 * j]; s += (y[j].x * y[j].x + y[j].y * y[j].y) + (y[j].z * y[j].z + y[j].w * y[j].w); }
+    for (int j = 0; j < 4; ++j) { y[j] = yr[64 * j]; for (int k = 1; k < nsum; ++k) y[j] = y[j] + yr[64 * j + (size_t)k * (MS * DM / 4)];
+        s += (y[j].x * y[j].x + y[j].y * y[j].y) + (y[j].z * y[j].z + y[j].w * y[j].w); }
     const float r1 = rsqrtf(wave_sum(s) * (1.f / DM) + EPS);
     const float* mb = mod + (size_t)bi * NMOD;
     const f32x4* gp = (const f32x4*)gpost + lane; const f32x4* ga = (const f32x4*)(mb + 2 * DM) + lane;
@@ -371,10 +392,11 @@
 #pragma unroll
     for (int j = 0; j < 4; ++j) { const f32x4 h = x1[j] * r2 * g2[64 * j] * (sc[64 * j] + 1.f) + sh[64 * j]; u32x2 w; w.x = cvtpk(h.x, h.y); w.y = cvtpk(h.z, h.w); o8[64 * j] = w; }
 }
-DI void p8_row(const float* yrow, const float* mod, const float* gpost, float* outrow, int bi, int lane) {
+DI void p8_row(const float* yrow, int nsum, const float* mod, const float* gpost, float* outrow, int bi, int lane) {
     const f32x4* yr = (const f32x4*)yrow + lane; f32x4 y[4]; float s = 0.f;
 #pragma unroll
-    for (int j = 0; j < 4; ++j) { y[j] = yr[64 * j]; s += (y[j].x * y[j].x + y[j].y * y[j].y) + (y[j].z * y[j].z + y[j].w * y[j].w); }
+    for (int j = 0; j < 4; ++j) { y[j] = yr[64 * j]; for (int k = 1; k < nsum; ++k) y[j] = y[j] + yr[64 * j + (size_t)k * (MS * DM / 4)];
+        s += (y[j].x * y[j].x + y[j].y * y[j].y) + (y[j].z * y[j].z + y[j].w * y[j].w); }
     const float r1 = rsqrtf(wave_sum(s) * (1.f / DM) + EPS);
     const f32x4* gp = (const f32x4*)gpost + lane; const f32x4* ga = (const f32x4*)(mod + (size_t)bi * NMOD + 5 * DM) + lane; f32x4* orow = (f32x4*)outrow + lane;
 #pragma unroll
@@ -427,65 +449,78 @@
     const int srow = tid >> 4, sch = tid & 15;
     const unsigned sdst0 = off_b(srow, sch), sdst1 = off_b(srow + 32, sch);
     u32x4 st[4];
-    auto issue = [&](int t, int isv) {
-        if (t < ncache) {
-            const float* src = isv ? C.cdv : C.cdk;
-            const size_t o0 = (size_t)(cbase + 64 * t + srow) * 512 + hh * 128 + sch * 8, o1 = o0 + (size_t)32 * 512;
-            st[0] = *(const u32x4*)(src + o0); st[1] = *(const u32x4*)(src + o0 + 4); st[2] = *(const u32x4*)(src + o1); st[3] = *(const u32x4*)(src + o1 + 4);
-        } else {
-            const bf16_t* g0 = C.U + (size_t)(tokbase + 64 * (t - ncache) + srow) * NIN + hh * 128 + sch * 8 + (isv ? 1024 : 512);
-            st[0] = *(const u32x4*)g0; st[1] = *(const u32x4*)(g0 + (size_t)32 * NIN);
-        }
+    auto issue_bf = [&](int t) {
+        const bf16_t* g0 = C.U + (size_t)(tokbase + 64 * (t - ncache) + srow) * NIN + hh * 128 + sch * 8 + 512; const bf16_t* g1 = g0 + (size_t)32 * NIN;
+        st[0] = *(const u32x4*)g0; st[1] = *(const u32x4*)g1; st[2] = *(const u32x4*)(g0 + 512); st[3] = *(const u32x4*)(g1 + 512);
     };
-    auto commit = [&](int t, int buf, int isv) {
+    auto commit_bf = [&](int buf) {
+        LAS char* kimg = lds + buf * 32768; LAS char* vimg = kimg + 16384;
+        *(LAS u32x4*)(kimg + sdst0) = st[0]; *(LAS u32x4*)(kimg + sdst1) = st[1]; *(LAS u32x4*)(vimg + sdst0) = st[2]; *(LAS u32x4*)(vimg + sdst1) = st[3];
+    };
+    auto issue_f32 = [&](int t, int isv) {
+        const float* src = isv ? C.cdv : C.cdk;
+        const size_t o0 = (size_t)(cbase + 64 * t + srow) * 512 + hh * 128 + sch * 8, o1 = o0 + (size_t)32 * 512;
+        st[0] = *(const u32x4*)(src + o0); st[1] = *(const u32x4*)(src + o0 + 4); st[2] = *(const u32x4*)(src + o1); st[3] = *(const u32x4*)(src + o1 + 4);
+    };
+    auto commit_f32 = [&](int buf, int isv) {
         LAS char* img = lds + buf * 32768 + (isv ? 16384 : 0);
-        if (t < ncache) { *(LAS u32x4*)(img + sdst0) = cvt8(st[0], st[1]); *(LAS u32x4*)(img + sdst1) = cvt8(st[2], st[3]); }
-        else { *(LAS u32x4*)(img + sdst0) = st[0]; *(LAS u32x4*)(img + sdst1) = st[1]; }
+        *(LAS u32x4*)(img + sdst0) = cvt8(st[0], st[1]); *(LAS u32x4*)(img + sdst1) = cvt8(st[2], st[3]);
     };
     const float slope = __builtin_amdgcn_exp2f(-2.f * (float)(hh + 1));
-    const float c1 = 0.125f * LOG2E, sl2 = slope * LOG2E;
+    const float sl2 = slope * LOG2E;
     f32x16 o[4];
 #pragma unroll
     for (int dt = 0; dt < 4; ++dt)
 #pragma unroll
         for (int i = 0; i < 16; ++i) o[dt][i] = 0.f;
-    float mrun = -1e30f, lrun = 0.f;
-
-    issue(Tmax, 0); commit(Tmax, 0, 0); issue(Tmax, 1); commit(Tmax, 0, 1); __syncthreads();
+    float mrun = 0.f, lrun = 0.f;
+
+    if (Tmax < ncache) { issue_f32(Tmax, 0); commit_f32(0, 0); issue_f32(Tmax, 1); commit_f32(0, 1); } else { issue_bf(Tmax); commit_bf(0); }
+    __syncthreads();
     int cur = 0;
     for (int t = Tmax; t >= 0; --t) {
         const bool comp = active && t <= Tw;
+        const bool nf32 = (t - 1) < ncache;
         const LAS char* kimg = lds + cur * 32768; const LAS char* vimg = kimg + 16384;
         bf16x8 P[4];
-        if (t > 0) issue(t - 1, 0);
+        if (t > 0) { if (nf32) issue_f32(t - 1, 0); else issue_bf(t - 1); }
         if (comp) {
+            const bool diag = (t == Tw);
             f32x16 s0, s1;
-#pragma unroll
-            for (int i = 0; i < 16; ++i) { s0[i] = 0.f; s1[i] = 0.f; }
+            const float kb0 = sl2 * (float)(64 * t + 4 * h) - mrun;
+            if (!diag) {
+#pragma unroll
+                for (int i = 0; i < 16; ++i) { const float ci = (float)((i & 3) + 8 * (i >> 2)); s0[i] = __builtin_fmaf(sl2, ci, kb0); s1[i] = __builtin_fmaf(sl2, ci + 32.f, kb0); }
+            } else {
+                float dq = (float)(qpos - 64 * t - 4 * h); asm volatile("" : "+v"(dq));
+                const float m2 = -2.f * sl2;
+#pragma unroll
+                for (int i = 0; i < 16; ++i) { const float ci = (float)((i & 3) + 8 * (i >> 2));
+                    s0[i] = __builtin_fmaf(m2, fmaxf(ci - dq, 0.f), __builtin_fmaf(sl2, ci, kb0)); s1[i] = __builtin_fmaf(m2, fmaxf(ci + 32.f - dq, 0.f), __builtin_fmaf(sl2, ci + 32.f, kb0)); }
+            }
 #pragma unroll
             for (int ds = 0; ds < 4; ++ds) {
                 const bf16x8 k0 = *(const LAS bf16x8*)(kimg + kaddr[ds]); const bf16x8 k1 = *(const LAS bf16x8*)(kimg + kaddr[ds] + 8192);
                 s0 = MFMA32(k0, qf[ds], s0); s1 = MFMA32(k1, qf[ds], s1); }
-            const float d0 = (float)(qpos - 64 * t - 4 * h);
-            float mx = -1e30f;
-#pragma unroll
-            for (int i = 0; i < 16; ++i) { const float ci = (float)((i & 3) + 8 * (i >> 2));
-                s0[i] = s0[i] * c1 - sl2 * fabsf(d0 - ci); s1[i] = s1[i] * c1 - sl2 * fabsf(d0 - 32.f - ci);
-                mx = fmaxf(mx, fmaxf(s0[i], s1[i])); }
+            float mx = fmaxf(s0[0], s1[0]);
+#pragma unroll
+            for (int i = 1; i < 16; ++i) mx = fmaxf(mx, fmaxf(s0[i], s1[i]));
             mx = xswap_max(mx);
-            const float mnew = fmaxf(mrun, mx);
-            if (__any(mnew > mrun)) { const float alpha = __builtin_amdgcn_exp2f(mrun - mnew); lrun *= alpha; mrun = mnew;
+            if (diag || __any(mx > 0.f)) {
+                const float dl = diag ? mx : fmaxf(mx, 0.f), alpha = diag ? 0.f : __builtin_amdgcn_exp2f(-dl); mrun += dl; lrun *= alpha;
+#pragma unroll
+                for (int i = 0; i < 16; ++i) { s0[i] -= dl; s1[i] -= dl; }
 #pragma unroll
                 for (int dt = 0; dt < 4; ++dt)
 #pragma unroll
                     for (int i = 0; i < 16; ++i) o[dt][i] *= alpha; }
             float ps = 0.f;
 #pragma unroll
-            for (int i = 0; i < 16; ++i) { s0[i] = __builtin_amdgcn_exp2f(s0[i] - mrun); s1[i] = __builtin_amdgcn_exp2f(s1[i] - mrun); ps += s0[i] + s1[i]; }
+            for (int i = 0; i < 16; ++i) { s0[i] = __builtin_amdgcn_exp2f(s0[i]); s1[i] = __builtin_amdgcn_exp2f(s1[i]); ps += s0[i] + s1[i]; }
             lrun += ps;
             P[0] = pack8<0>(s0); P[1] = pack8<1>(s0); P[2] = pack8<0>(s1); P[3] = pack8<1>(s1);
         }
-        if (t > 0) { commit(t - 1, cur ^ 1, 0); issue(t - 1, 1); }
+        if (t > 0 && nf32) { commit_f32(cur ^ 1, 0); issue_f32(t - 1, 1); }
         if (comp) {
 #pragma unroll
             for (int dt = 0; dt < 4; ++dt)
@@ -493,7 +528,7 @@
                 for (int ks = 0; ks < 4; ++ks) { const s16x4 lo = trr(vimg + vaddr[0][dt] + 4096 * ks), hi = trr(vimg + vaddr[1][dt] + 4096 * ks);
                     o[dt] = MFMA32(cat8(lo, hi), P[ks], o[dt]); }
         }
-        if (t > 0) commit(t - 1, cur ^ 1, 1);
+        if (t > 0) { if (nf32) commit_f32(cur ^ 1, 1); else commit_bf(cur ^ 1); }
         __syncthreads();
         cur ^= 1;
     }
@@ -522,7 +557,7 @@
     __syncthreads();
 }
 
-constexpr float SB_THR = -200.f;
+constexpr float SB_THR = -150.f;
 DI void sb_unit(const Ctx& C, LAS char* lds, bool sample, int b, int hh, int qb) {
     int tid_ = threadIdx.x; asm volatile("" : "+v"(tid_));
     const int tid = tid_, lane = tid & 63, r = lane & 31, h = lane >> 5, w = __builtin_amdgcn_readfirstlane(tid >> 6);
@@ -573,7 +608,6 @@
         if (t < ncache) { *(LAS u32x4*)(img + sdst0) = cvt8(st[0], st[1]); *(LAS u32x4*)(img + sdst1) = cvt8(st[2], st[3]); }
         else { *(LAS u32x4*)(img + sdst0) = st[0]; *(LAS u32x4*)(img + sdst1) = st[1]; }
     };
-    const float c1 = 0.125f * LOG2E;
     f32x16 o[2];
 #pragma unroll
     for (int dt = 0; dt < 2; ++dt)
@@ -595,19 +629,19 @@
 #define SB_HALF(KT) { \
                 f32x16 z; _Pragma("unroll") for (int i = 0; i < 16; ++i) z[i] = 0.f; \
                 _Pragma("unroll") for (int ds = 0; ds < 4; ++ds) { const bf16x8 kf = *(const LAS bf16x8*)(img + kaddr[ds] + 8192 * (KT)); z = MFMA32(kf, qf[ds], z); } \
-                f32x16 ln, hi_f; float sm = 0.f; \
-                _Pragma("unroll") for (int i = 0; i < 16; ++i) { const float z2 = z[i] * c1; const float e = __builtin_amdgcn_exp2f(-fabsf(z2)); \
-                    const float sp = fmaxf(z2, 0.f) + __builtin_amdgcn_logf(1.f + e); \
-                    const bool earlier = !diag || ((32 * (KT) + (i & 3) + 8 * (i >> 2) + 4 * h) < qi); \
-                    ln[i] = earlier ? -sp : 0.f; z[i] = earlier ? (z2 - sp) : -1e30f; sm += ln[i]; } \
+                f32x16 ln; float sm = 0.f; \
+                if (!diag) { \
+                    _Pragma("unroll") for (int i = 0; i < 16; ++i) { const float e = __builtin_amdgcn_exp2f(-fabsf(z[i])); \
+                        const float sp = fmaxf(z[i], 0.f) + __builtin_amdgcn_logf(1.f + e); ln[i] = -sp; z[i] -= sp; sm -= sp; } \
+                } else { \
+                    _Pragma("unroll") for (int i = 0; i < 16; ++i) { const float e = __builtin_amdgcn_exp2f(-fabsf(z[i])); \
+                        const float sp = fmaxf(z[i], 0.f) + __builtin_amdgcn_logf(1.f + e); \
+                        const bool earlier = (32 * (KT) + (i & 3) + 8 * (i >> 2) + 4 * h) < qi; \
+                        ln[i] = earlier ? -sp : 0.f; z[i] = earlier ? (z[i] - sp) : -1e30f; sm += ln[i]; } \
+                } \
                 sm = xswap_add(sm); \
-                u32x4 ph0, ph1, pl0, pl1; \
-                _Pragma("unroll") for (int k2 = 0; k2 < 4; ++k2) { \
-                    const unsigned a = cvtpk(ln[2 * k2], ln[2 * k2 + 1]); ph0[k2] = a; pl0[k2] = cvtpk(ln[2 * k2] - __uint_as_float(a << 16), ln[2 * k2 + 1] - __uint_as_float(a & 0xffff0000u)); \
-                    const unsigned bq = cvtpk(ln[8 + 2 * k2], ln[9 + 2 * k2]); ph1[k2] = bq; pl1[k2] = cvtpk(ln[8 + 2 * k2] - __uint_as_float(bq << 16), ln[9 + 2 * k2] - __uint_as_float(bq & 0xffff0000u)); } \
                 f32x16 bt; _Pragma("unroll") for (int i = 0; i < 16; ++i) bt[i] = carry; \
-                bt = MFMA32(tri[0], __builtin_bit_cast(bf16x8, ph0), bt); bt = MFMA32(tri[1], __builtin_bit_cast(bf16x8, ph1), bt); \
-                bt = MFMA32(tri[0], __builtin_bit_cast(bf16x8, pl0), bt); bt = MFMA32(tri[1], __builtin_bit_cast(bf16x8, pl1), bt); \
+                bt = MFMA32(tri[0], pack8<0>(ln), bt); bt = MFMA32(tri[1], pack8<1>(ln), bt); \
                 _Pragma("unroll") for (int i = 0; i < 16; ++i) z[i] = __builtin_amdgcn_exp2f(z[i] + bt[i]); \
                 P[2 * (KT)] = pack8<0>(z); P[2 * (KT) + 1] = pack8<1>(z); \
                 carry += sm; tsum += sm; }
@@ -726,7 +760,7 @@
     float* mod = (float*)(ws + WS_MOD);
     bf16_t* Win_t = (bf16_t*)(ws + WS_WIN); bf16_t* Wout_t = (bf16_t*)(ws + WS_WOUT); bf16_t* Wup_t = (bf16_t*)(ws + WS_WUP); bf16_t* Wdn_t = (bf16_t*)(ws + WS_WDN);
     bf16_t* XN = (bf16_t*)(ws + WS_XN); bf16_t* U = (bf16_t*)(ws + WS_U); bf16_t* MIX = (bf16_t*)(ws + WS_MIX); bf16_t* HB = (bf16_t*)(ws + WS_HB);
-    float* Y = (float*)(ws + WS_Y);
+    float* Y = (float*)(ws + WS_Y); float* YP = (float*)(ws + WS_YP);
     const float* xp = p.in[0]; const float* xs = p.in[1];
     volatile LAS unsigned* bst = (volatile LAS unsigned*)(lds + LDS_MISC + 32);
     if (tid < 2) bst[tid] = 0u;
@@ -749,7 +783,8 @@
         }
         }
     }
-    grid.sync();
+    if (p.ws == nullptr) grid.sync();
+    xcd_barrier(bar);
     for (int rep = 0; rep < REP_SYNC; ++rep) xcd_barrier(bar);
     for (int rep = 0; rep < REP_ROW; ++rep)
     for (int row = gw; row < MT; row += NGW) {
@@ -758,10 +793,10 @@
     }
     xcd_barrier(bar);
     {
-        pg8::Gemm g{XN, Win_t, MT, NIN, DM}; pg8::StaticOrder S; S.init(MT, NIN, G, (int)blockIdx.x);
+        pg8::Gemm g{XN, Win_t, MT, NIN, DM}; pg8::StaticOrder S; S.init(MT, NIN, G, (int)blockIdx.x, DM);
         pg8::EpiQKV E{U, p.out};
         pg8::gemm_phase<pg8::EpiQKV, pg8::StaticOrder, true, true>(lds, g, S, E);
-#if REP_GEMM > 1
+#if REP_GEMM > 1 || defined(REP_G1)
         __syncthreads(); pg8::gemm_phase<pg8::EpiQKV, pg8::StaticOrder, true, true>(lds, g, S, E);
 #endif
     }
@@ -784,6 +819,9 @@
             else if (idx < att::N_DS + att::N_DP) { const int j = idx - att::N_DS; is_diff = true; sample = false; ub = (j & 31) >> 2; uh = j & 3; uu = 15 - (j >> 5); }
             else if (idx < att::N_DS + att::N_DP + att::N_SP) { const int j = idx - att::N_DS - att::N_DP; is_diff = false; sample = false; ub = (j & 63) >> 3; uh = j & 7; uu = 7 - (j >> 6); }
             else { const int j = idx - att::N_DS - att::N_DP - att::N_SP; is_diff = false; sample = true; ub = j >> 3; uh = j & 7; uu = 0; }
+#ifdef ATT_MASK
+            if (rep > 0) { const int cls = is_diff ? (sample ? 1 : 2) : (sample ? 8 : 4); if (!(cls & ATT_MASK)) continue; }
+#endif
             if (is_diff) att::diff_unit(C, (LAS char*)lds, sample, ub, uh, uu);
             else att::sb_unit(C, (LAS char*)lds, sample, ub, uh, uu);
         }
@@ -791,46 +829,46 @@
 #endif
     xcd_barrier(bar);
     {
-        pg8::Gemm g{MIX, Wout_t, MT, DM, DM}; pg8::StaticOrder S; S.init(MT, DM, G, (int)blockIdx.x);
-        pg8::EpiF32 E{Y, DM};
-        pg8::gemm_phase<pg8::EpiF32, pg8::StaticOrder, true, true>(lds, g, S, E);
-#if REP_GEMM > 1
-        __syncthreads(); pg8::gemm_phase<pg8::EpiF32, pg8::StaticOrder, true, true>(lds, g, S, E);
+        pg8::Gemm g{MIX, Wout_t, MT, DM, DM}; pg8::SplitOrder S; S.init(MP, MT, DM, G, (int)blockIdx.x, DM, NSPLIT_O);
+        pg8::EpiF32 E{Y, DM, YP};
+        pg8::gemm_phase<pg8::EpiF32, pg8::SplitOrder, true, true>(lds, g, S, E);
+#if REP_GEMM > 1 || defined(REP_G2)
+        __syncthreads(); pg8::gemm_phase<pg8::EpiF32, pg8::SplitOrder, true, true>(lds, g, S, E);
 #endif
     }
     xcd_barrier(bar);
     for (int rep = 0; rep < REP_ROW; ++rep)
     for (int row = gw; row < MT; row += NGW) {
         const float* xr = row < MP ? xp + (size_t)row * DM : xs + (size_t)(row - MP) * DM;
-        p5_row(xr, Y + (size_t)row * DM, mod, p.in[11], p.in[19], p.out + (size_t)row * DM, XN + (size_t)row * DM, row_bi(row), lane);
+        p5_row(xr, row < MP ? Y + (size_t)row * DM : YP + (size_t)(row - MP) * DM, row < MP ? 1 : NSPLIT_O, mod, p.in[11], p.in[19], p.out + (size_t)row * DM, XN + (size_t)row * DM, row_bi(row), lane);
     }
     xcd_barrier(bar);
     {
-        pg8::Gemm g{XN, Wup_t, MT, DFF, DM}; pg8::StaticOrder S; S.init(MT, DFF, G, (int)blockIdx.x);
+        pg8::Gemm g{XN, Wup_t, MT, DFF, DM}; pg8::StaticOrder S; S.init(MT, DFF, G, (int)blockIdx.x, DM);
         pg8::EpiRelu2 E{HB, DFF};
         pg8::gemm_phase<pg8::EpiRelu2, pg8::StaticOrder, true, true>(lds, g, S, E);
-#if REP_GEMM > 1
+#if REP_GEMM > 1 || defined(REP_G3)
         __syncthreads(); pg8::gemm_phase<pg8::EpiRelu2, pg8::StaticOrder, true, true>(lds, g, S, E);
 #endif
     }
     xcd_barrier(bar);
     {
-        pg8::Gemm g{HB, Wdn_t, MT, DM, DFF}; pg8::StaticOrder S; S.init(MT, DM, G, (int)blockIdx.x);
-        pg8::EpiF32 E{Y, DM};
-        pg8::gemm_phase<pg8::EpiF32, pg8::StaticOrder, true, true>(lds, g, S, E);
-#if REP_GEMM > 1
-        __syncthreads(); pg8::gemm_phase<pg8::EpiF32, pg8::StaticOrder, true, true>(lds, g, S, E);
+        pg8::Gemm g{HB, Wdn_t, MT, DM, DFF}; pg8::SplitOrder S; S.init(MP, MT, DM, G, (int)blockIdx.x, DFF, NSPLIT_D);
+        pg8::EpiF32 E{Y, DM, YP};
+        pg8::gemm_phase<pg8::EpiF32, pg8::SplitOrder, true, true>(lds, g, S, E);
+#if REP_GEMM > 1 || defined(REP_G4)
+        __syncthreads(); pg8::gemm_phase<pg8::EpiF32, pg8::SplitOrder, true, true>(lds, g, S, E);
 #endif
     }
     xcd_barrier(bar);
     for (int row = gw; row < MT; row += NGW)
-        p8_row(Y + (size_t)row * DM, mod, p.in[20], p.out + (size_t)row * DM, row_bi(row), lane);
+        p8_row(row < MP ? Y + (size_t)row * DM : YP + (size_t)(row - MP) * DM, row < MP ? 1 : NSPLIT_D, mod, p.in[20], p.out + (size_t)row * DM, row_bi(row), lane);
 }
 
 extern "C" void kernel_launch(void* const* d_in, const int* in_sizes, int n_in, void* d_out, int out_size, void* d_ws, size_t ws_size, hipStream_t stream) {
     static int grid_blocks = 0;
     if (grid_blocks == 0) {
-        if (n_in != 23 || ws_size < WS_END) { fprintf(stderr, "kernel_launch: unexpected n_in %d / ws_size %zu\n", n_in, ws_size); grid_blocks = -1; return; }
+        if (n_in != 23 || ws_size < WS_END2) { fprintf(stderr, "kernel_launch: unexpected n_in %d / ws_size %zu\n", n_in, ws_size); grid_blocks = -1; return; }
         int dev = 0, cus = 0, per_cu = 0;
         hipGetDevice(&dev);
         hipDeviceGetAttribute(&cus, hipDeviceAttributeMultiprocessorCount, dev);
```

Measured after the change: 894.8 us. 6.7% less time.
